# Kernel optimization log

Measured on AMD Instinct MI355X. Metric: run time of the kernel, lower is better.

Reference implementation:

```python
"""One inference step of a hybrid decoder trunk (DEPTH layers) for a prompt group and a sample group sharing weights.

Per layer (parallel gated branches, Griffin/Hawk-style merge):
  h = rmsnorm(x)
  [u_pool | q | k | v | g_a | g_b] = h @ w_in            (one combined input projection)
  A = multi-scale causal pooling mixer on u_pool (4 channel groups, trailing windows 2/4/8/16)
  B = sliding-window GQA (window 128, QK-norm, NoPE, per-head attention sinks) on q, k, v
  x = x + w_out( sigmoid(g_a) * (A @ w_pool_proj) + sigmoid(g_b) * (B @ w_attn_proj) )
  x = x + SwiGLU(rmsnorm(x))

Inputs:
  x_prompt   (BATCH, SEQ, D_MODEL)        positions 0..SEQ-1
  x_sample   (DEC_BATCH, DEC_SEQ, D_MODEL) positions PAST_LEN..PAST_LEN+DEC_SEQ-1
  cache_k, cache_v (DEPTH, DEC_BATCH, W_BUF, N_KV_HEADS, HEAD_DIM): QK-normed keys / values of the
             last W_BUF = min(WINDOW, PAST_LEN) positions (contiguous window buffer, oldest first)
  state_pool (DEPTH, DEC_BATCH, POOL_BUF, POOL_WIDTH): last POOL_BUF pooling-branch input rows
  weights with a leading DEPTH axis.
Returns (y_prompt, y_sample, new_k_prompt, new_v_prompt, new_pool_prompt,
         new_k_sample, new_v_sample, new_pool_sample):
  y_prompt (BATCH, SEQ, D_MODEL); y_sample (DEC_BATCH, DEC_SEQ, D_MODEL)
  new_k_prompt, new_v_prompt (DEPTH, BATCH, W_BUF, N_KV_HEADS, HEAD_DIM)
  new_pool_prompt (DEPTH, BATCH, POOL_BUF, POOL_WIDTH)
  new_k_sample, new_v_sample (DEPTH, DEC_BATCH, W_BUF, N_KV_HEADS, HEAD_DIM)
  new_pool_sample (DEPTH, DEC_BATCH, POOL_BUF, POOL_WIDTH)
"""
import jax, jax.numpy as jnp
from jax import lax
import numpy as np

D_MODEL = 1024
BATCH = 8
SEQ = 2048
DEPTH = 1
DEC_BATCH = 128
DEC_SEQ = 1
PAST_LEN = 8192

POOL_WINDOWS = (2, 4, 8, 16)
POOL_GROUPS = len(POOL_WINDOWS)
POOL_GROUP_WIDTH = 128
POOL_WIDTH = POOL_GROUPS * POOL_GROUP_WIDTH
POOL_BUF = max(POOL_WINDOWS) - 1
N_HEADS = 8
N_KV_HEADS = 2
HEAD_DIM = 64
GROUP = N_HEADS // N_KV_HEADS
Q_WIDTH = N_HEADS * HEAD_DIM
KV_WIDTH = N_KV_HEADS * HEAD_DIM
WINDOW = 128
BLOCK = WINDOW
D_FF = ((8 * D_MODEL + 3 * 256 - 1) // (3 * 256)) * 256
IN_WIDTH = POOL_WIDTH + Q_WIDTH + 2 * KV_WIDTH + 2 * D_MODEL
EPS = 1e-6
NEG = -1e30


def rms_norm(x, g):
    xf = x.astype(jnp.float32)
    y = xf * lax.rsqrt(jnp.mean(xf * xf, axis=-1, keepdims=True) + EPS)
    return (y * g.astype(jnp.float32)).astype(x.dtype)


def split_in(h, w_in, q_norm, k_norm):
    z = h @ w_in
    idx = np.cumsum([POOL_WIDTH, Q_WIDTH, KV_WIDTH, KV_WIDTH, D_MODEL]).tolist()
    u, q, k, v, ga, gb = jnp.split(z, idx, axis=-1)
    lead = z.shape[:-1]
    q = rms_norm(q.reshape(*lead, N_HEADS, HEAD_DIM), q_norm)
    k = rms_norm(k.reshape(*lead, N_KV_HEADS, HEAD_DIM), k_norm)
    v = v.reshape(*lead, N_KV_HEADS, HEAD_DIM)
    return u, q, k, v, ga, gb


def pool_mix(u_ext, pos, mix_w, scale):
    """u_ext: (N, POOL_BUF + T, POOL_WIDTH), the POOL_BUF preceding rows then the T new rows.
    pos: (T,) absolute positions of the new rows. Trailing mean over min(w, pos+1) rows minus the token."""
    n, _, c = u_ext.shape
    t = pos.shape[0]
    uf = u_ext.astype(jnp.float32)
    cs = jnp.concatenate([jnp.zeros((n, 1, c), jnp.float32), jnp.cumsum(uf, axis=1)], axis=1)
    end = cs[:, POOL_BUF + 1:]
    u_new = uf[:, POOL_BUF:]
    outs = []
    for g, w in enumerate(POOL_WINDOWS):
        sl = slice(g * POOL_GROUP_WIDTH, (g + 1) * POOL_GROUP_WIDTH)
        start = cs[:, POOL_BUF + 1 - w: POOL_BUF + 1 - w + t, sl]
        cnt = jnp.minimum(pos + 1, w).astype(jnp.float32)[None, :, None]
        outs.append((end[..., sl] - start) / cnt - u_new[..., sl])
    y = jnp.stack(outs, axis=2).astype(u_ext.dtype)
    y = jnp.einsum("ntgc,gcd->ntgd", y, mix_w).reshape(n, t, POOL_WIDTH)
    return y * scale


def sink_attention(q, k, v, mask, sinks):
    """q: (N, Tq, N_HEADS, D); k, v: (N, Tk, N_KV_HEADS, D); mask broadcastable to (N, KVH, G, Tq, Tk)."""
    n, tq = q.shape[:2]
    qg = q.reshape(n, tq, N_KV_HEADS, GROUP, HEAD_DIM)
    s = jnp.einsum("nqkgd,nskd->nkgqs", qg, k).astype(jnp.float32) * (HEAD_DIM ** -0.5)
    s = jnp.where(mask, s, NEG)
    sink = sinks.astype(jnp.float32).reshape(N_KV_HEADS, GROUP)[None, :, :, None, None]
    m = jnp.maximum(jnp.max(s, axis=-1, keepdims=True), sink)
    p = jnp.exp(s - m)
    denom = jnp.sum(p, axis=-1, keepdims=True) + jnp.exp(sink - m)
    o = jnp.einsum("nkgqs,nskd->nqkgd", (p / denom).astype(v.dtype), v)
    return o.reshape(n, tq, Q_WIDTH)


def merge_branches(y_pool, y_attn, ga, gb, w_pool_proj, w_attn_proj, w_out):
    merged = jax.nn.sigmoid(ga) * (y_pool @ w_pool_proj) + jax.nn.sigmoid(gb) * (y_attn @ w_attn_proj)
    return merged @ w_out


def swiglu(h, w_gate, w_up, w_down):
    return (jax.nn.silu(h @ w_gate) * (h @ w_up)) @ w_down


def prompt_layer(x, w_buf, norm1, w_in, q_norm, k_norm, sinks, pool_mix_w, pool_scale,
                 w_pool_proj, w_attn_proj, w_out, norm2, w_gate, w_up, w_down):
    b, s, _ = x.shape
    h = rms_norm(x, norm1)
    u, q, k, v, ga, gb = split_in(h, w_in, q_norm, k_norm)
    pos = jnp.arange(s)
    u_ext = jnp.concatenate([jnp.zeros((b, POOL_BUF, POOL_WIDTH), u.dtype), u], axis=1)
    y_pool = pool_mix(u_ext, pos, pool_mix_w, pool_scale)
    nb = s // BLOCK
    qb = q.reshape(b * nb, BLOCK, N_HEADS, HEAD_DIM)

    def band(a):
        ab = a.reshape(b, nb, BLOCK, N_KV_HEADS, HEAD_DIM)
        prev = jnp.concatenate([jnp.zeros_like(ab[:, :1]), ab[:, :-1]], axis=1)
        return jnp.concatenate([prev, ab], axis=2).reshape(b * nb, 2 * BLOCK, N_KV_HEADS, HEAD_DIM)

    kk, vv = band(k), band(v)
    blk = jnp.arange(nb)[:, None]
    qpos = blk * BLOCK + jnp.arange(BLOCK)[None, :]
    kpos = (blk - 1) * BLOCK + jnp.arange(2 * BLOCK)[None, :]
    d = qpos[:, :, None] - kpos[:, None, :]
    mask = (kpos[:, None, :] >= 0) & (d >= 0) & (d <= WINDOW)
    mask = jnp.broadcast_to(mask[None], (b, nb, BLOCK, 2 * BLOCK)).reshape(b * nb, 1, 1, BLOCK, 2 * BLOCK)
    y_attn = sink_attention(qb, kk, vv, mask, sinks).reshape(b, s, Q_WIDTH)
    x = x + merge_branches(y_pool, y_attn, ga, gb, w_pool_proj, w_attn_proj, w_out)
    x = x + swiglu(rms_norm(x, norm2), w_gate, w_up, w_down)
    return x, k[:, s - w_buf:], v[:, s - w_buf:], u[:, s - POOL_BUF:]


def sample_layer(x, cache_k, cache_v, state_pool, norm1, w_in, q_norm, k_norm, sinks, pool_mix_w,
                 pool_scale, w_pool_proj, w_attn_proj, w_out, norm2, w_gate, w_up, w_down):
    _, t, _ = x.shape
    w_buf = cache_k.shape[1]
    h = rms_norm(x, norm1)
    u, q, k, v, ga, gb = split_in(h, w_in, q_norm, k_norm)
    pos = PAST_LEN + jnp.arange(t)
    u_ext = jnp.concatenate([state_pool, u], axis=1)
    y_pool = pool_mix(u_ext, pos, pool_mix_w, pool_scale)
    kk = jnp.concatenate([cache_k, k], axis=1)
    vv = jnp.concatenate([cache_v, v], axis=1)
    kpos = jnp.concatenate([PAST_LEN - w_buf + jnp.arange(w_buf), pos])
    d = pos[:, None] - kpos[None, :]
    mask = ((d >= 0) & (d <= WINDOW))[None, None, None]
    y_attn = sink_attention(q, kk, vv, mask, sinks)
    x = x + merge_branches(y_pool, y_attn, ga, gb, w_pool_proj, w_attn_proj, w_out)
    x = x + swiglu(rms_norm(x, norm2), w_gate, w_up, w_down)
    return x, kk[:, -w_buf:], vv[:, -w_buf:], u_ext[:, -POOL_BUF:]


def setup_inputs(seed: int = 0) -> dict:
    key = jax.random.key(seed)
    ks = jax.random.split(key, 20)
    w_buf = min(WINDOW, PAST_LEN)
    f32 = jnp.float32

    def nrm(k, shape, scale):
        return jax.random.normal(k, shape, f32) * scale

    return {
        "x_prompt": nrm(ks[0], (BATCH, SEQ, D_MODEL), 1.0),
        "x_sample": nrm(ks[1], (DEC_BATCH, DEC_SEQ, D_MODEL), 1.0),
        "cache_k": nrm(ks[2], (DEPTH, DEC_BATCH, w_buf, N_KV_HEADS, HEAD_DIM), 1.0),
        "cache_v": nrm(ks[3], (DEPTH, DEC_BATCH, w_buf, N_KV_HEADS, HEAD_DIM), 1.0),
        "state_pool": nrm(ks[4], (DEPTH, DEC_BATCH, POOL_BUF, POOL_WIDTH), 1.0),
        "norm1": 1.0 + nrm(ks[5], (DEPTH, D_MODEL), 0.05),
        "w_in": nrm(ks[6], (DEPTH, D_MODEL, IN_WIDTH), D_MODEL ** -0.5),
        "q_norm": 1.0 + nrm(ks[7], (DEPTH, HEAD_DIM), 0.05),
        "k_norm": 1.0 + nrm(ks[8], (DEPTH, HEAD_DIM), 0.05),
        "sinks": nrm(ks[9], (DEPTH, N_HEADS), 0.5),
        "pool_mix_w": nrm(ks[10], (DEPTH, POOL_GROUPS, POOL_GROUP_WIDTH, POOL_GROUP_WIDTH), POOL_GROUP_WIDTH ** -0.5),
        "pool_scale": 1.0 + nrm(ks[11], (DEPTH, POOL_WIDTH), 0.1),
        "w_pool_proj": nrm(ks[12], (DEPTH, POOL_WIDTH, D_MODEL), POOL_WIDTH ** -0.5),
        "w_attn_proj": nrm(ks[13], (DEPTH, Q_WIDTH, D_MODEL), Q_WIDTH ** -0.5),
        "w_out": nrm(ks[14], (DEPTH, D_MODEL, D_MODEL), D_MODEL ** -0.5),
        "norm2": 1.0 + nrm(ks[15], (DEPTH, D_MODEL), 0.05),
        "w_gate": nrm(ks[16], (DEPTH, D_MODEL, D_FF), D_MODEL ** -0.5),
        "w_up": nrm(ks[17], (DEPTH, D_MODEL, D_FF), D_MODEL ** -0.5),
        "w_down": nrm(ks[18], (DEPTH, D_FF, D_MODEL), D_FF ** -0.5),
    }


def reference(x_prompt, x_sample, cache_k, cache_v, state_pool, norm1, w_in, q_norm, k_norm, sinks,
              pool_mix_w, pool_scale, w_pool_proj, w_attn_proj, w_out, norm2, w_gate, w_up, w_down):
    w_buf = cache_k.shape[2]
    xp, xs = x_prompt, x_sample
    kp, vp, pp, ksn, vsn, psn = [], [], [], [], [], []
    for l in range(DEPTH):
        shared = (norm1[l], w_in[l], q_norm[l], k_norm[l], sinks[l], pool_mix_w[l], pool_scale[l],
                  w_pool_proj[l], w_attn_proj[l], w_out[l], norm2[l], w_gate[l], w_up[l], w_down[l])
        xp, k_l, v_l, p_l = prompt_layer(xp, w_buf, *shared)
        xs, ks_l, vs_l, ps_l = sample_layer(xs, cache_k[l], cache_v[l], state_pool[l], *shared)
        kp.append(k_l); vp.append(v_l); pp.append(p_l)
        ksn.append(ks_l); vsn.append(vs_l); psn.append(ps_l)
    return (xp, xs, jnp.stack(kp), jnp.stack(vp), jnp.stack(pp), jnp.stack(ksn), jnp.stack(vsn), jnp.stack(psn))
```

## Files before the change

kernel.hip:

```cpp
#include <hip/hip_runtime.h>
#include <hip/hip_cooperative_groups.h>
#include <cstdio>
#include <cstdint>
namespace cg = cooperative_groups;

#define LAS __attribute__((address_space(3)))
typedef unsigned short bf16_t;
typedef short bf16x8 __attribute__((ext_vector_type(8)));
typedef short s16x4 __attribute__((ext_vector_type(4)));
typedef float f32x4 __attribute__((ext_vector_type(4)));
typedef float f32x16 __attribute__((ext_vector_type(16)));
typedef unsigned u32x4 __attribute__((ext_vector_type(4)));
typedef unsigned u32x2 __attribute__((ext_vector_type(2)));

constexpr int D = 1024, SEQ = 2048, NB = 8, MP = NB * SEQ, NS = 128, MV = MP + NS, MPAD = 16640;
constexpr int INW = 3328, FF = 2816, PW = 512;
constexpr int ZC_Q = 512, ZC_K = 1024, ZC_V = 1152, ZC_GA = 1280, ZC_GB = 2304;
constexpr float EPS = 1e-6f;
constexpr float LOG2E = 1.4426950408889634f;
constexpr float C2 = 0.125f * LOG2E;
constexpr size_t O_Y = 0, O_KP = 16908288, O_VP = 17039360, O_PP = 17170432, O_KS = 17231872, O_VS = 19329024, O_PS = 21426176;
constexpr size_t MiB = 1u << 20;
constexpr size_t WS_SUMSQ = 0;
constexpr size_t WS_BAR = 1 * MiB, WS_BAR_BYTES = 16384;
constexpr size_t WS_WIN = 2 * MiB, WS_MIX = 9 * MiB, WS_WCAT = 10 * MiB, WS_WOUT = 12 * MiB, WS_WGU = 14 * MiB, WS_WDN = 25 * MiB;
constexpr size_t WS_RA = 32 * MiB;
constexpr size_t WS_RB = 65 * MiB;
constexpr size_t WS_YPRE = 98 * MiB;
constexpr size_t WS_Z = 115 * MiB;
constexpr size_t WS_END = 222 * MiB;
constexpr int LDS_BYTES = 147456;
constexpr int LDS_MISC = 135168;

__device__ __forceinline__ unsigned cvt_pk_bf16(float lo, float hi) { unsigned r; asm("v_cvt_pk_bf16_f32 %0, %1, %2" : "=v"(r) : "v"(lo), "v"(hi)); return r; }
__device__ __forceinline__ float bflo(unsigned u) { return __uint_as_float(u << 16); }
__device__ __forceinline__ float bfhi(unsigned u) { return __uint_as_float(u & 0xffff0000u); }
__device__ __forceinline__ float bf1(bf16_t u) { return __uint_as_float(((unsigned)u) << 16); }
__device__ __forceinline__ float fsigmoid(float x) { return __builtin_amdgcn_rcpf(1.0f + __builtin_amdgcn_exp2f(-x * LOG2E)); }
__device__ __forceinline__ float wave_sum(float v) {
#pragma unroll
    for (int o = 1; o < 64; o <<= 1) v += __shfl_xor(v, o);
    return v;
}
__device__ __forceinline__ float wave_max(float v) {
#pragma unroll
    for (int o = 1; o < 64; o <<= 1) v = fmaxf(v, __shfl_xor(v, o));
    return v;
}
#define LDS_WAIT() asm volatile("s_waitcnt lgkmcnt(0)" ::: "memory")

namespace pg8 {
constexpr int BM = 256, BK = 64, HALF = 128, HTB = HALF * BK * 2, STAGE_BYTES = 8 * HTB, NXCD = 8, WGM = 8;
__host__ __device__ __forceinline__ int lds_byte(int r, int c) { const int st = (r >> 4) * 2 + (c >> 5), rr = r & 15, cc = c & 31, ob = rr * 64 + cc * 2; return st * 1024 + (ob ^ (((ob >> 9) & 1) << 5)); }
__host__ __device__ __forceinline__ void stage_rc(int b, int& R, int& C) { const int st = b / 1024, sb = b % 1024, swz = sb ^ (((sb >> 9) & 1) << 5); R = (st >> 1) * 16 + swz / 64; C = (st & 1) * 32 + (swz % 64) / 2; }
__host__ __device__ __forceinline__ int perm32(int rho) { const int n = rho >> 4, i = rho & 15; return 8 * (i >> 2) + 4 * n + (i & 3); }

struct Unit { int pm, pn; };
struct Gemm { const bf16_t* A; const bf16_t* Bt; int lda, ldb, K, a_pn_bytes, midt; };

struct StaticOrder {
    int nM, nN, nwg, G, c;
    __device__ void init(int M, int N, int G_, int c_) { nM = M / BM; nN = N / BM; nwg = nM * nN; G = G_; c = c_; }
    __device__ bool next(int i, Unit& u) const {
        const long L = (long)i * G + c; if (L >= nwg) return false;
        int wgid = (int)L; { const int q = nwg / NXCD, r = nwg % NXCD, xcd = wgid % NXCD, off = wgid / NXCD; wgid = (xcd < r ? xcd * (q + 1) : r * (q + 1) + (xcd - r) * q) + off; }
        const int nig = WGM * nN, gid = wgid / nig, fm = gid * WGM, gsz = (nM - fm) < WGM ? (nM - fm) : WGM;
        u.pm = fm + ((wgid % nig) % gsz); u.pn = (wgid % nig) / gsz; return true;
    }
};

template <class Epi>
__device__ __forceinline__ void gemm_phase(LAS unsigned char* lds, const Gemm g, const StaticOrder& S, const Epi& E) {
    const int tid = threadIdx.x, wid = __builtin_amdgcn_readfirstlane(tid >> 6), lane = tid & 63, wr = wid >> 2, wc = wid & 3, fr = lane & 15, fq = lane >> 4;
    const int K = g.K, nt = K / BK;
    unsigned voffA[2], voffB[2];
#pragma unroll
    for (int i = 0; i < 2; ++i) { int R, C; stage_rc(tid * 16 + i * 8192, R, C); const int Rb = (R & ~31) + perm32(R & 31);
        voffA[i] = (unsigned)(R * g.lda + C) * 2u; voffB[i] = (unsigned)(Rb * g.ldb + C) * 2u; }
    const size_t kstep = (size_t)(BK * 2);
    const size_t hstepA = (size_t)HALF * g.lda * 2, hstepB = (size_t)HALF * g.ldb * 2;
    const size_t tstepA = 2 * hstepA, tstepB = 2 * hstepB;
    const unsigned ldsw = (unsigned)wid * 1024u;
    const int aoff = lds_byte(wr * 64 + fr, fq * 8), boff = lds_byte(wc * 32 + fr, fq * 8);
#define PG8_SA(b, h) (((b) * 2 + (h)) * HTB)
#define PG8_SB(b, h) ((4 + (b) * 2 + (h)) * HTB)
#define PG8_STAGE(bufoff, gbase, voff) do { _Pragma("unroll") for (int _i = 0; _i < 2; ++_i) \
        __builtin_amdgcn_global_load_lds((const unsigned*)((const char*)(gbase) + (voff)[_i]), (LAS unsigned*)(lds + (bufoff) + ldsw + _i * 8192), 16, 0, 0); } while (0)
#define PG8_LDA(dst, b, h) do { _Pragma("unroll") for (int m = 0; m < 4; ++m) _Pragma("unroll") for (int k = 0; k < 2; ++k) dst[m][k] = *(const LAS bf16x8*)(lds + PG8_SA(b, h) + aoff + m * 2048 + k * 1024); } while (0)
#define PG8_LDB(dst, b, h) do { _Pragma("unroll") for (int n = 0; n < 2; ++n) _Pragma("unroll") for (int k = 0; k < 2; ++k) dst[n][k] = *(const LAS bf16x8*)(lds + PG8_SB(b, h) + boff + n * 2048 + k * 1024); } while (0)
#define PG8_MMA(ai, bj, At, Bt) do { __builtin_amdgcn_s_setprio(1); _Pragma("unroll") for (int m = 0; m < 4; ++m) _Pragma("unroll") for (int n = 0; n < 2; ++n) _Pragma("unroll") for (int k = 0; k < 2; ++k) \
        acc[ai][bj][m][n] = __builtin_amdgcn_mfma_f32_16x16x32_bf16(Bt[n][k], At[m][k], acc[ai][bj][m][n], 0, 0, 0); __builtin_amdgcn_s_setprio(0); } while (0)
#define PG8_WAIT_V(n) asm volatile("s_waitcnt vmcnt(" #n ")" ::: "memory")
#define PG8_WAIT_L(n) asm volatile("s_waitcnt lgkmcnt(" #n ")" ::: "memory")
#define PG8_BAR __builtin_amdgcn_s_barrier()
#define PG8_SCHED __builtin_amdgcn_sched_barrier(0)
    Unit cur, nxt; int ui = 0;
    if (!S.next(0, cur)) return;
    f32x4 acc[2][2][4][2];
#pragma unroll
    for (int a = 0; a < 2; ++a)
#pragma unroll
        for (int b = 0; b < 2; ++b)
#pragma unroll
            for (int m = 0; m < 4; ++m)
#pragma unroll
                for (int n = 0; n < 2; ++n) acc[a][b][m][n] = (f32x4){0.f, 0.f, 0.f, 0.f};
    bf16x8 At[4][2], B0[2][2], B1[2][2];
    const char* cA = (const char*)g.A + (size_t)cur.pm * tstepA + (size_t)cur.pn * g.a_pn_bytes; const char* cB = (const char*)g.Bt + (size_t)cur.pn * tstepB;
    PG8_STAGE(PG8_SB(0, 0), cB, voffB); PG8_STAGE(PG8_SB(0, 1), cB + hstepB, voffB); PG8_STAGE(PG8_SA(0, 0), cA, voffA); PG8_STAGE(PG8_SA(0, 1), cA + hstepA, voffA);
    if (wr == 1) PG8_BAR;
    PG8_WAIT_V(2); PG8_BAR;
    PG8_STAGE(PG8_SB(1, 0), cB + kstep, voffB); PG8_STAGE(PG8_SA(1, 0), cA + kstep, voffA); PG8_STAGE(PG8_SB(1, 1), cB + hstepB + kstep, voffB);
    PG8_WAIT_V(6); PG8_BAR;
    for (;;) {
        const bool has_next = S.next(ui + 1, nxt);
        const char* nA = has_next ? (const char*)g.A + (size_t)nxt.pm * tstepA + (size_t)nxt.pn * g.a_pn_bytes : cA; const char* nB = has_next ? (const char*)g.Bt + (size_t)nxt.pn * tstepB : cB;
#pragma unroll 1
        for (int t = 0; t < nt; t += 2) {
            const bool last = (t == nt - 2);
            if constexpr (Epi::HAS_MID) { if (t == g.midt) { E.mid(acc, cur, wr, wc, fr, fq); } PG8_SCHED; }
            const char* a1 = cA + (size_t)(t + 1) * kstep;
            const char* a2 = last ? nA : cA + (size_t)(t + 2) * kstep; const char* b2 = last ? nB : cB + (size_t)(t + 2) * kstep;
            const char* a3 = a2 + kstep; const char* b3 = b2 + kstep;
            PG8_LDB(B0, 0, 0); PG8_LDB(B1, 0, 1); PG8_SCHED; PG8_LDA(At, 0, 0); PG8_STAGE(PG8_SA(1, 1), a1 + hstepA, voffA);
            PG8_WAIT_V(8); PG8_WAIT_L(0); PG8_BAR; PG8_MMA(0, 0, At, B0); PG8_MMA(0, 1, At, B1); PG8_BAR; PG8_SCHED;
            PG8_LDA(At, 0, 1); PG8_STAGE(PG8_SB(0, 0), b2, voffB); PG8_STAGE(PG8_SB(0, 1), b2 + hstepB, voffB); PG8_STAGE(PG8_SA(0, 0), a2, voffA);
            PG8_WAIT_V(8); PG8_WAIT_L(0); PG8_BAR; PG8_MMA(1, 0, At, B0); PG8_MMA(1, 1, At, B1); PG8_BAR; PG8_SCHED;
            PG8_LDB(B0, 1, 0); PG8_LDB(B1, 1, 1); PG8_SCHED; PG8_LDA(At, 1, 0); PG8_STAGE(PG8_SA(0, 1), a2 + hstepA, voffA);
            PG8_WAIT_V(8); PG8_WAIT_L(0); PG8_BAR; PG8_MMA(0, 0, At, B0); PG8_MMA(0, 1, At, B1); PG8_BAR; PG8_SCHED;
            PG8_LDA(At, 1, 1); PG8_STAGE(PG8_SB(1, 0), b3, voffB); PG8_STAGE(PG8_SB(1, 1), b3 + hstepB, voffB); PG8_STAGE(PG8_SA(1, 0), a3, voffA);
            PG8_WAIT_V(8); PG8_WAIT_L(0); PG8_BAR; PG8_MMA(1, 0, At, B0); PG8_MMA(1, 1, At, B1); PG8_BAR; PG8_SCHED;
        }
        if (wr == 0) PG8_BAR;
        E(acc, cur, wr, wc, fr, fq);
        if (!has_next) break;
#pragma unroll
        for (int a = 0; a < 2; ++a)
#pragma unroll
            for (int b = 0; b < 2; ++b)
#pragma unroll
                for (int m = 0; m < 4; ++m)
#pragma unroll
                    for (int n = 0; n < 2; ++n) acc[a][b][m][n] = (f32x4){0.f, 0.f, 0.f, 0.f};
        cur = nxt; cA = nA; cB = nB; ++ui;
        if (wr == 1) PG8_BAR;
    }
    PG8_WAIT_V(0);
    PG8_BAR;
#undef PG8_SA
#undef PG8_SB
#undef PG8_STAGE
#undef PG8_LDA
#undef PG8_LDB
#undef PG8_MMA
#undef PG8_WAIT_V
#undef PG8_WAIT_L
#undef PG8_BAR
#undef PG8_SCHED
}

typedef f32x4 Acc[2][2][4][2];
__device__ __forceinline__ u32x4 pack8(const f32x4 v0, const f32x4 v1) { u32x4 w; w.x = cvt_pk_bf16(v0[0], v0[1]); w.y = cvt_pk_bf16(v0[2], v0[3]); w.z = cvt_pk_bf16(v1[0], v1[1]); w.w = cvt_pk_bf16(v1[2], v1[3]); return w; }

struct EpiZ {
    static constexpr bool HAS_MID = false;
    bf16_t* Z;
    __device__ __forceinline__ void operator()(Acc& acc, const Unit& u, int wr, int wc, int fr, int fq) const {
        int row0 = u.pm * BM + wr * 64 + fr; asm volatile("" : "+v"(row0)); const int col0 = u.pn * BM + wc * 32 + 8 * fq; const bool sig = u.pn >= 5;
#pragma unroll
        for (int ai = 0; ai < 2; ++ai)
#pragma unroll
            for (int m = 0; m < 4; ++m) { bf16_t* rowp = Z + (size_t)(row0 + ai * HALF + m * 16) * INW + col0;
#pragma unroll
                for (int bj = 0; bj < 2; ++bj) { f32x4 v0 = acc[ai][bj][m][0], v1 = acc[ai][bj][m][1];
                    if (sig) {
#pragma unroll
                        for (int e = 0; e < 4; ++e) { v0[e] = fsigmoid(v0[e]); v1[e] = fsigmoid(v1[e]); } }
                    *(u32x4*)(rowp + bj * HALF) = pack8(v0, v1); } }
    }
};
struct EpiBf {
    static constexpr bool HAS_MID = false;
    bf16_t* O; int ldc;
    __device__ __forceinline__ void operator()(Acc& acc, const Unit& u, int wr, int wc, int fr, int fq) const {
        int row0 = u.pm * BM + wr * 64 + fr; asm volatile("" : "+v"(row0)); const int col0 = u.pn * BM + wc * 32 + 8 * fq;
#pragma unroll
        for (int ai = 0; ai < 2; ++ai)
#pragma unroll
            for (int m = 0; m < 4; ++m) { bf16_t* rowp = O + (size_t)(row0 + ai * HALF + m * 16) * ldc + col0;
#pragma unroll
                for (int bj = 0; bj < 2; ++bj) *(u32x4*)(rowp + bj * HALF) = pack8(acc[ai][bj][m][0], acc[ai][bj][m][1]); }
    }
};
struct EpiMerge {
    static constexpr bool HAS_MID = true;
    const bf16_t* Z; bf16_t* O;
    __device__ __forceinline__ void mid(Acc& acc, const Unit& u, int wr, int wc, int fr, int fq) const {
        int row0 = u.pm * BM + wr * 64 + fr; asm volatile("" : "+v"(row0)); const int col0 = u.pn * BM + wc * 32 + 8 * fq;
#pragma unroll
        for (int ai = 0; ai < 2; ++ai)
#pragma unroll
            for (int m = 0; m < 4; ++m) { const bf16_t* zr = Z + (size_t)(row0 + ai * HALF + m * 16) * INW + col0;
#pragma unroll
                for (int bj = 0; bj < 2; ++bj) { const u32x4 a = *(const u32x4*)(zr + ZC_GA + bj * HALF), b = *(const u32x4*)(zr + ZC_GB + bj * HALF);
#pragma unroll
                    for (int e = 0; e < 4; ++e) { const float r0 = bflo(a[e]) * __builtin_amdgcn_rcpf(bflo(b[e])), r1 = bfhi(a[e]) * __builtin_amdgcn_rcpf(bfhi(b[e]));
                        acc[ai][bj][m][e >> 1][(e & 1) * 2] *= r0; acc[ai][bj][m][e >> 1][(e & 1) * 2 + 1] *= r1; } }
                asm volatile("" ::: "memory"); }
    }
    __device__ __forceinline__ void operator()(Acc& acc, const Unit& u, int wr, int wc, int fr, int fq) const {
        int row0 = u.pm * BM + wr * 64 + fr; asm volatile("" : "+v"(row0)); const int col0 = u.pn * BM + wc * 32 + 8 * fq;
#pragma unroll
        for (int ai = 0; ai < 2; ++ai)
#pragma unroll
            for (int m = 0; m < 4; ++m) { const size_t row = (size_t)(row0 + ai * HALF + m * 16); const bf16_t* zr = Z + row * INW + col0; bf16_t* rowp = O + row * D + col0;
#pragma unroll
                for (int bj = 0; bj < 2; ++bj) { const u32x4 b = *(const u32x4*)(zr + ZC_GB + bj * HALF); f32x4 v0 = acc[ai][bj][m][0], v1 = acc[ai][bj][m][1];
                    v0[0] *= bflo(b[0]); v0[1] *= bfhi(b[0]); v0[2] *= bflo(b[1]); v0[3] *= bfhi(b[1]); v1[0] *= bflo(b[2]); v1[1] *= bfhi(b[2]); v1[2] *= bflo(b[3]); v1[3] *= bfhi(b[3]);
                    *(u32x4*)(rowp + bj * HALF) = pack8(v0, v1); } }
    }
};
struct EpiX1 {
    static constexpr bool HAS_MID = false;
    const float* xp; const float* xs; float* out; bf16_t* X1B; float* sumsq;
    __device__ __forceinline__ void operator()(Acc& acc, const Unit& u, int wr, int wc, int fr, int fq) const {
        int row0 = u.pm * BM + wr * 64 + fr; asm volatile("" : "+v"(row0)); const int col0 = u.pn * BM + wc * 32 + 8 * fq;
#pragma unroll
        for (int ai = 0; ai < 2; ++ai)
#pragma unroll
            for (int m = 0; m < 4; ++m) { const int row = row0 + ai * HALF + m * 16; const bool valid = row < MV;
                const float* xr = (row < MP ? xp + (size_t)row * D : xs + (size_t)(valid ? row - MP : 0) * D) + col0;
                float ss = 0.f;
#pragma unroll
                for (int bj = 0; bj < 2; ++bj) { f32x4 v0 = acc[ai][bj][m][0], v1 = acc[ai][bj][m][1];
                    if (valid) { v0 += *(const f32x4*)(xr + bj * HALF); v1 += *(const f32x4*)(xr + bj * HALF + 4);
                        *(f32x4*)(out + (size_t)row * D + col0 + bj * HALF) = v0; *(f32x4*)(out + (size_t)row * D + col0 + bj * HALF + 4) = v1; }
                    ss += (v0[0] * v0[0] + v0[1] * v0[1]) + (v0[2] * v0[2] + v0[3] * v0[3]) + (v1[0] * v1[0] + v1[1] * v1[1]) + (v1[2] * v1[2] + v1[3] * v1[3]);
                    *(u32x4*)(X1B + (size_t)row * D + col0 + bj * HALF) = pack8(v0, v1); }
                ss += __shfl_xor(ss, 16); ss += __shfl_xor(ss, 32);
                if (fq == 0) atomicAdd(sumsq + row, ss); }
    }
};
struct EpiAct {
    static constexpr bool HAS_MID = false;
    const float* sumsq; bf16_t* ACT;
    __device__ __forceinline__ void operator()(Acc& acc, const Unit& u, int wr, int wc, int fr, int fq) const {
        int row0 = u.pm * BM + wr * 64 + fr; asm volatile("" : "+v"(row0)); const int col0 = u.pn * HALF + wc * 32 + 8 * fq;
#pragma unroll
        for (int ai = 0; ai < 2; ++ai)
#pragma unroll
            for (int m = 0; m < 4; ++m) { const int row = row0 + ai * HALF + m * 16; const float rstd = __builtin_amdgcn_rsqf(sumsq[row] * (1.0f / D) + EPS);
                f32x4 o[2];
#pragma unroll
                for (int n = 0; n < 2; ++n)
#pragma unroll
                    for (int e = 0; e < 4; ++e) { const float gt = acc[ai][0][m][n][e] * rstd, up = acc[ai][1][m][n][e] * rstd; o[n][e] = gt * up * fsigmoid(gt); }
                *(u32x4*)(ACT + (size_t)row * FF + col0) = pack8(o[0], o[1]); }
    }
};
struct EpiY {
    static constexpr bool HAS_MID = false;
    float* out;
    __device__ __forceinline__ void operator()(Acc& acc, const Unit& u, int wr, int wc, int fr, int fq) const {
        int row0 = u.pm * BM + wr * 64 + fr; asm volatile("" : "+v"(row0)); const int col0 = u.pn * BM + wc * 32 + 8 * fq;
#pragma unroll
        for (int ai = 0; ai < 2; ++ai)
#pragma unroll
            for (int m = 0; m < 4; ++m) { const int row = row0 + ai * HALF + m * 16;
                if (row < MV) { float* orow = out + (size_t)row * D + col0;
#pragma unroll
                    for (int bj = 0; bj < 2; ++bj) { const f32x4 a = *(const f32x4*)(orow + bj * HALF), b = *(const f32x4*)(orow + bj * HALF + 4);
                        *(f32x4*)(orow + bj * HALF) = a + acc[ai][bj][m][0]; *(f32x4*)(orow + bj * HALF + 4) = b + acc[ai][bj][m][1]; } } }
    }
};
}

struct SrcPlain { const float* W; int N; __device__ __forceinline__ float operator()(int k, int n) const { return W[(size_t)k * N + n]; } };
struct SrcMix { const float* mix; const float* scale;
    __device__ __forceinline__ float operator()(int kk, int n) const { const int g = n >> 7, j = n & 127; return ((kk >> 7) == (g & 1)) ? mix[((size_t)g * 128 + (kk & 127)) * 128 + j] * scale[n] : 0.f; } };
struct SrcCat { const float* wp; const float* wa;
    __device__ __forceinline__ float operator()(int k, int n) const { return k < 512 ? wp[(size_t)k * D + n] : wa[(size_t)(k - 512) * D + n]; } };
struct SrcGU { const float* wg; const float* wu; const float* nrm;
    __device__ __forceinline__ float operator()(int k, int n) const { const int t = n >> 8, j = n & 255, col = 128 * t + (j & 127); const float* w = (const float*)((uintptr_t)wg + (uintptr_t)(j >> 7) * ((uintptr_t)wu - (uintptr_t)wg)); return w[(size_t)k * FF + col] * nrm[k]; } };

template <class Src>
__device__ __forceinline__ void transpose_item(const Src src, bf16_t* WT, int ldk, int nblk, int item, LAS float* scr, int lane) {
    const int kb = item / nblk, nb = item % nblk, k0 = 64 * kb, n0 = 32 * nb;
#pragma unroll 8
    for (int i = 0; i < 32; ++i) { const int kk = 2 * i + (lane >> 5); scr[kk * 33 + (lane & 31)] = src(k0 + kk, n0 + (lane & 31)); }
    LDS_WAIT();
    const int c = lane & 7;
#pragma unroll
    for (int j = 0; j < 4; ++j) { const int n = (lane >> 3) + 8 * j; const LAS float* s = scr + (8 * c) * 33 + n;
        u32x4 o; o.x = cvt_pk_bf16(s[0 * 33], s[1 * 33]); o.y = cvt_pk_bf16(s[2 * 33], s[3 * 33]); o.z = cvt_pk_bf16(s[4 * 33], s[5 * 33]); o.w = cvt_pk_bf16(s[6 * 33], s[7 * 33]);
        *(u32x4*)(WT + (size_t)(n0 + n) * ldk + k0 + 8 * c) = o; }
    LDS_WAIT();
}

struct Args { const float* in[19]; float* out; unsigned char* ws; int ph_lo, ph_hi; };

template <class Epi>
__device__ __forceinline__ void small_gemm(LAS unsigned char* lds, const bf16_t* A, int lda, const bf16_t* Bt, int ldb, int K, int vcu, int G, const Epi& E) {
    const int tid = threadIdx.x, lane = tid & 63, wave = __builtin_amdgcn_readfirstlane(tid >> 6), fr = lane & 15, fq = lane >> 4, rh = wave & 1, ks = wave >> 1;
    const int kq = K >> 2, nsteps = kq >> 5;
    for (int u = vcu; u < 256; u += G) {
        const int r0 = 32 * (u & 3) + 16 * rh, n0 = 16 * (u >> 2);
        const bf16_t* ap = A + (size_t)(r0 + fr) * lda + ks * kq + 8 * fq; const bf16_t* bp = Bt + (size_t)(n0 + fr) * ldb + ks * kq + 8 * fq;
        f32x4 acc = (f32x4){0.f, 0.f, 0.f, 0.f};
#pragma unroll 8
        for (int s = 0; s < nsteps; ++s) { const bf16x8 af = *(const bf16x8*)(ap + 32 * s), bf = *(const bf16x8*)(bp + 32 * s);
            acc = __builtin_amdgcn_mfma_f32_16x16x32_bf16(bf, af, acc, 0, 0, 0); }
        LAS f32x4* red = (LAS f32x4*)lds;
        red[(ks * 2 + rh) * 64 + lane] = acc;
        __syncthreads();
        if (ks == 0) { const f32x4 p0 = red[(0 * 2 + rh) * 64 + lane], p1 = red[(1 * 2 + rh) * 64 + lane], p2 = red[(2 * 2 + rh) * 64 + lane], p3 = red[(3 * 2 + rh) * 64 + lane];
            E(p0, p1, p2, p3, r0 + fr, n0 + 4 * fq, fq); }
        __syncthreads();
    }
}
struct SEpiMerge { const bf16_t* Z; bf16_t* O;
    __device__ __forceinline__ void operator()(f32x4 p0, f32x4 p1, f32x4 p2, f32x4 p3, int n, int c, int fq) const {
        const bf16_t* zr = Z + (size_t)(MP + n) * INW + c; const u32x2 a = *(const u32x2*)(zr + ZC_GA), b = *(const u32x2*)(zr + ZC_GB);
        const f32x4 pool = p0 + p1, attn = p2 + p3;
        u32x2 w; w.x = cvt_pk_bf16(bflo(a.x) * pool[0] + bflo(b.x) * attn[0], bfhi(a.x) * pool[1] + bfhi(b.x) * attn[1]);
        w.y = cvt_pk_bf16(bflo(a.y) * pool[2] + bflo(b.y) * attn[2], bfhi(a.y) * pool[3] + bfhi(b.y) * attn[3]);
        *(u32x2*)(O + (size_t)(MP + n) * D + c) = w; } };
struct SEpiX1 { const float* xs; float* out; bf16_t* X1B; float* sumsq;
    __device__ __forceinline__ void operator()(f32x4 p0, f32x4 p1, f32x4 p2, f32x4 p3, int n, int c, int fq) const {
        const f32x4 v = *(const f32x4*)(xs + (size_t)n * D + c) + ((p0 + p1) + (p2 + p3));
        *(f32x4*)(out + (size_t)(MP + n) * D + c) = v;
        u32x2 w; w.x = cvt_pk_bf16(v[0], v[1]); w.y = cvt_pk_bf16(v[2], v[3]); *(u32x2*)(X1B + (size_t)(MP + n) * D + c) = w;
        float ss = (v[0] * v[0] + v[1] * v[1]) + (v[2] * v[2] + v[3] * v[3]); ss += __shfl_xor(ss, 16); ss += __shfl_xor(ss, 32);
        if (fq == 0) atomicAdd(sumsq + MP + n, ss); } };
struct SEpiY { float* out;
    __device__ __forceinline__ void operator()(f32x4 p0, f32x4 p1, f32x4 p2, f32x4 p3, int n, int c, int fq) const {
        float* o = out + (size_t)(MP + n) * D + c; *(f32x4*)o = *(const f32x4*)o + ((p0 + p1) + (p2 + p3)); } };


__device__ __forceinline__ int crow(int r, int hi) { return (r & 3) + 8 * (r >> 2) + 4 * hi; }
constexpr int KS_STRIDE = 144, VT_STRIDE = 520, LDS_VT = 256 * KS_STRIDE  , LDS_SMP = 73728;

__device__ __forceinline__ void attn_prompt_unit(const Args& a, LAS unsigned char* lds, int unit) {
    const int tid = threadIdx.x, lane = tid & 63, wave = __builtin_amdgcn_readfirstlane(tid >> 6);
    const int kh = unit & 1, qb = (unit >> 1) & 15, b = unit >> 5;
    const bf16_t* Z = (const bf16_t*)(a.ws + WS_Z); bf16_t* YY = (bf16_t*)(a.ws + WS_RB);
    const float* qnw = a.in[7]; const float* knw = a.in[8]; const float* sinks = a.in[9];
    const size_t rowbase = (size_t)b * SEQ; const int key0 = (qb - 1) * 128;
    {
        const int j = tid >> 1, half = tid & 1, pos = key0 + j; float v[32];
        if (pos >= 0) { const u32x4* src = (const u32x4*)(Z + (rowbase + pos) * INW + ZC_K + kh * 64 + 32 * half);
#pragma unroll
            for (int c = 0; c < 4; ++c) { const u32x4 w = src[c];
#pragma unroll
                for (int e = 0; e < 4; ++e) { v[c * 8 + 2 * e] = bflo(w[e]); v[c * 8 + 2 * e + 1] = bfhi(w[e]); } } }
        else {
#pragma unroll
            for (int i = 0; i < 32; ++i) v[i] = 0.f; }
        float ss = 0.f;
#pragma unroll
        for (int i = 0; i < 32; ++i) ss += v[i] * v[i];
        ss += __shfl_xor(ss, 1);
        const float rstd = __builtin_amdgcn_rsqf(ss * (1.0f / 64) + EPS);
#pragma unroll
        for (int c = 0; c < 8; ++c) { const f32x4 w = *(const f32x4*)(knw + 32 * half + 4 * c);
#pragma unroll
            for (int e = 0; e < 4; ++e) v[4 * c + e] = v[4 * c + e] * rstd * w[e]; }
        LAS u32x4* dst = (LAS u32x4*)(lds + j * KS_STRIDE + 64 * half);
#pragma unroll
        for (int c = 0; c < 4; ++c) { u32x4 w;
#pragma unroll
            for (int e = 0; e < 4; ++e) w[e] = cvt_pk_bf16(v[c * 8 + 2 * e], v[c * 8 + 2 * e + 1]);
            dst[c] = w; }
        if (qb == 15 && j >= 128) { float* o = a.out + O_KP + ((size_t)(b * 128 + (j - 128)) * 2 + kh) * 64 + 32 * half;
#pragma unroll
            for (int c = 0; c < 8; ++c) *(f32x4*)(o + 4 * c) = (f32x4){v[4 * c], v[4 * c + 1], v[4 * c + 2], v[4 * c + 3]}; }
    }
#pragma unroll
    for (int i = 0; i < 4; ++i) { const int c = tid + 512 * i, key = c & 255, dch = c >> 8, pos = key0 + key;
        u32x4 w = (u32x4){0u, 0u, 0u, 0u};
        if (pos >= 0) w = *(const u32x4*)(Z + (rowbase + pos) * INW + ZC_V + kh * 64 + 8 * dch);
        LAS bf16_t* vt = (LAS bf16_t*)(lds + LDS_VT) + key;
#pragma unroll
        for (int e = 0; e < 4; ++e) { vt[(8 * dch + 2 * e) * (VT_STRIDE / 2)] = (bf16_t)(w[e] & 0xffffu); vt[(8 * dch + 2 * e + 1) * (VT_STRIDE / 2)] = (bf16_t)(w[e] >> 16); }
        if (qb == 15 && key >= 128) { float* o = a.out + O_VP + ((size_t)(b * 128 + (key - 128)) * 2 + kh) * 64 + 8 * dch;
            *(f32x4*)o = (f32x4){bflo(w[0]), bfhi(w[0]), bflo(w[1]), bfhi(w[1])}; *(f32x4*)(o + 4) = (f32x4){bflo(w[2]), bfhi(w[2]), bflo(w[3]), bfhi(w[3])}; } }
    __syncthreads();
    const int hq = 4 * kh + (wave >> 1), ql = lane & 31, h = lane >> 5;
    const float sink2 = sinks[hq] * LOG2E;
#pragma unroll 1
    for (int gi = 0; gi < 2; ++gi) {
        const int g = 2 * (wave & 1) + gi; const size_t qrow = rowbase + (size_t)qb * 128 + 32 * g + ql;
        bf16x8 qf[4];
        { float v[32]; const bf16_t* qp = Z + qrow * INW + ZC_Q + hq * 64 + 8 * h;
#pragma unroll
            for (int ds = 0; ds < 4; ++ds) { const u32x4 w = *(const u32x4*)(qp + 16 * ds);
#pragma unroll
                for (int e = 0; e < 4; ++e) { v[ds * 8 + 2 * e] = bflo(w[e]); v[ds * 8 + 2 * e + 1] = bfhi(w[e]); } }
            float ss = 0.f;
#pragma unroll
            for (int i = 0; i < 32; ++i) ss += v[i] * v[i];
            ss += __shfl_xor(ss, 32);
            const float sc = __builtin_amdgcn_rsqf(ss * (1.0f / 64) + EPS) * C2;
#pragma unroll
            for (int ds = 0; ds < 4; ++ds) { const f32x4 w0 = *(const f32x4*)(qnw + 16 * ds + 8 * h), w1 = *(const f32x4*)(qnw + 16 * ds + 8 * h + 4); u32x4 p;
                p.x = cvt_pk_bf16(v[ds * 8 + 0] * sc * w0[0], v[ds * 8 + 1] * sc * w0[1]); p.y = cvt_pk_bf16(v[ds * 8 + 2] * sc * w0[2], v[ds * 8 + 3] * sc * w0[3]);
                p.z = cvt_pk_bf16(v[ds * 8 + 4] * sc * w1[0], v[ds * 8 + 5] * sc * w1[1]); p.w = cvt_pk_bf16(v[ds * 8 + 6] * sc * w1[2], v[ds * 8 + 7] * sc * w1[3]);
                qf[ds] = __builtin_bit_cast(bf16x8, p); } }
        f32x16 sc[5];
#pragma unroll
        for (int i = 0; i < 5; ++i) { f32x16 acc = {};
#pragma unroll
            for (int ds = 0; ds < 4; ++ds) { const bf16x8 kf = *(const LAS bf16x8*)(lds + (32 * (g + i) + ql) * KS_STRIDE + 32 * ds + 16 * h);
                acc = __builtin_amdgcn_mfma_f32_32x32x16_bf16(kf, qf[ds], acc, 0, 0, 0); }
            sc[i] = acc; }
        const int qr = 32 * g + ql; float mx = -1e30f;
#pragma unroll
        for (int i = 0; i < 5; ++i)
#pragma unroll
            for (int r = 0; r < 16; ++r) { const int j = 32 * (g + i) + crow(r, h); const bool valid = (j >= qr) && (j <= qr + 128) && (qb > 0 || j >= 128);
                const float s = valid ? sc[i][r] : -1e30f; sc[i][r] = s; mx = fmaxf(mx, s); }
        mx = fmaxf(mx, __shfl_xor(mx, 32));
        const float mref = fmaxf(mx, sink2); float lsum = 0.f;
#pragma unroll
        for (int i = 0; i < 5; ++i)
#pragma unroll
            for (int r = 0; r < 16; ++r) { const float p = __builtin_amdgcn_exp2f(sc[i][r] - mref); sc[i][r] = p; lsum += p; }
        lsum += __shfl_xor(lsum, 32);
        const float inv = 1.0f / (lsum + __builtin_amdgcn_exp2f(sink2 - mref));
        f32x16 o[2]; o[0] = (f32x16){}; o[1] = (f32x16){};
#pragma unroll
        for (int i = 0; i < 5; ++i)
#pragma unroll
            for (int s2 = 0; s2 < 2; ++s2) { u32x4 pw;
#pragma unroll
                for (int e = 0; e < 4; ++e) pw[e] = cvt_pk_bf16(sc[i][8 * s2 + 2 * e], sc[i][8 * s2 + 2 * e + 1]);
                const bf16x8 pf = __builtin_bit_cast(bf16x8, pw);
#pragma unroll
                for (int dt = 0; dt < 2; ++dt) { const LAS unsigned char* vp = lds + LDS_VT + (32 * dt + ql) * VT_STRIDE + 2 * (32 * (g + i) + 16 * s2 + 4 * h);
                    const u32x2 lo = *(const LAS u32x2*)vp, hi2 = *(const LAS u32x2*)(vp + 16);
                    const u32x4 vw = (u32x4){lo.x, lo.y, hi2.x, hi2.y};
                    o[dt] = __builtin_amdgcn_mfma_f32_32x32x16_bf16(__builtin_bit_cast(bf16x8, vw), pf, o[dt], 0, 0, 0); } }
        bf16_t* yp = YY + qrow * D + 512 + hq * 64 + 4 * h;
#pragma unroll
        for (int dt = 0; dt < 2; ++dt)
#pragma unroll
            for (int rq = 0; rq < 4; ++rq) { u32x2 w; w.x = cvt_pk_bf16(o[dt][4 * rq] * inv, o[dt][4 * rq + 1] * inv); w.y = cvt_pk_bf16(o[dt][4 * rq + 2] * inv, o[dt][4 * rq + 3] * inv);
                *(u32x2*)(yp + 32 * dt + 8 * rq) = w; }
    }
    __syncthreads();
}

__device__ __forceinline__ void attn_sample_unit(const Args& a, LAS unsigned char* lds, int n) {
    const int tid = threadIdx.x, lane = tid & 63, wave = __builtin_amdgcn_readfirstlane(tid >> 6);
    const int hq = wave, kh = wave >> 2;
    const bf16_t* zrow = (const bf16_t*)(a.ws + WS_Z) + (size_t)(MP + n) * INW; bf16_t* YY = (bf16_t*)(a.ws + WS_RB);
    const float* ck = a.in[2] + (size_t)n * 16384; const float* cv = a.in[3] + (size_t)n * 16384;
    LAS float* qs = (LAS float*)(lds + LDS_SMP + wave * 1024); LAS float* ps = qs + 64;
    const float xq = bf1(zrow[ZC_Q + hq * 64 + lane]); const float ssq = wave_sum(xq * xq);
    const float qn = xq * __builtin_amdgcn_rsqf(ssq * (1.0f / 64) + EPS) * a.in[7][lane] * C2;
    const float xk = bf1(zrow[ZC_K + kh * 64 + lane]); const float ssk = wave_sum(xk * xk);
    const float kn = xk * __builtin_amdgcn_rsqf(ssk * (1.0f / 64) + EPS) * a.in[8][lane];
    const float vn = bf1(zrow[ZC_V + kh * 64 + lane]);
    const float s_new = wave_sum(qn * kn);
    if ((wave & 3) == 0) { a.out[O_KS + (size_t)n * 16384 + (127 * 2 + kh) * 64 + lane] = kn; a.out[O_VS + (size_t)n * 16384 + (127 * 2 + kh) * 64 + lane] = vn; }
    qs[lane] = qn; LDS_WAIT();
    float s0 = 0.f, s1 = 0.f;
    { const f32x4* k0 = (const f32x4*)(ck + (size_t)(lane * 2 + kh) * 64); const f32x4* k1 = (const f32x4*)(ck + (size_t)((lane + 64) * 2 + kh) * 64);
#pragma unroll
        for (int c = 0; c < 16; ++c) { const f32x4 q4 = *(const LAS f32x4*)(qs + 4 * c), x0 = k0[c], x1 = k1[c];
            s0 += (q4[0] * x0[0] + q4[1] * x0[1]) + (q4[2] * x0[2] + q4[3] * x0[3]); s1 += (q4[0] * x1[0] + q4[1] * x1[1]) + (q4[2] * x1[2] + q4[3] * x1[3]); } }
    const float sink2 = a.in[9][hq] * LOG2E;
    const float mref = fmaxf(fmaxf(wave_max(fmaxf(s0, s1)), s_new), sink2);
    const float p0 = __builtin_amdgcn_exp2f(s0 - mref), p1 = __builtin_amdgcn_exp2f(s1 - mref), pn = __builtin_amdgcn_exp2f(s_new - mref);
    const float l = wave_sum(p0 + p1) + pn + __builtin_amdgcn_exp2f(sink2 - mref);
    ps[lane] = p0; ps[lane + 64] = p1; LDS_WAIT();
    float o = pn * vn;
#pragma unroll 8
    for (int j = 0; j < 128; ++j) o += ps[j] * cv[(size_t)(j * 2 + kh) * 64 + lane];
    YY[(size_t)(MP + n) * D + 512 + hq * 64 + lane] = (bf16_t)(cvt_pk_bf16(o / l, 0.f) & 0xffffu);
    { const f32x4* sk = (const f32x4*)(ck + 128); const f32x4* sv = (const f32x4*)(cv + 128); f32x4* dk = (f32x4*)(a.out + O_KS + (size_t)n * 16384); f32x4* dv = (f32x4*)(a.out + O_VS + (size_t)n * 16384);
        for (int i = tid; i < 127 * 32; i += 512) { dk[i] = sk[i]; dv[i] = sv[i]; } }
    LDS_WAIT();
}

__device__ __forceinline__ void pool_items(const Args& a, int gtid, int gthreads) {
    const bf16_t* Z = (const bf16_t*)(a.ws + WS_Z); bf16_t* YPRE = (bf16_t*)(a.ws + WS_YPRE); const float* sp = a.in[4];
    for (int it = gtid; it < MV * 64; it += gthreads) {
        const int row = it >> 6, cg8 = it & 63, c0 = 8 * cg8, w = 2 << (cg8 >> 4);
        const u32x4 un = *(const u32x4*)(Z + (size_t)row * INW + c0);
        float u[8], s[8];
#pragma unroll
        for (int e = 0; e < 4; ++e) { u[2 * e] = bflo(un[e]); u[2 * e + 1] = bfhi(un[e]); }
#pragma unroll
        for (int e = 0; e < 8; ++e) s[e] = u[e];
        float rc;
        if (row < MP) {
            const int b = row >> 11, t = row & 2047, cnt = min(w, t + 1); rc = 1.0f / (float)cnt;
            for (int i = 1; i < cnt; ++i) { const u32x4 x = *(const u32x4*)(Z + (size_t)(row - i) * INW + c0);
#pragma unroll
                for (int e = 0; e < 4; ++e) { s[2 * e] += bflo(x[e]); s[2 * e + 1] += bfhi(x[e]); } }
            if (t >= SEQ - 15) { float* o = a.out + O_PP + ((size_t)b * 15 + (t - (SEQ - 15))) * PW + c0;
                *(f32x4*)o = (f32x4){u[0], u[1], u[2], u[3]}; *(f32x4*)(o + 4) = (f32x4){u[4], u[5], u[6], u[7]}; }
        } else {
            const int n = row - MP; rc = 1.0f / (float)w; const float* st = sp + (size_t)n * 15 * PW + c0;
            for (int i = 1; i < w; ++i) { const f32x4 x0 = *(const f32x4*)(st + (size_t)(15 - i) * PW), x1 = *(const f32x4*)(st + (size_t)(15 - i) * PW + 4);
#pragma unroll
                for (int e = 0; e < 4; ++e) { s[e] += x0[e]; s[4 + e] += x1[e]; } }
            float* o = a.out + O_PS + (size_t)n * 15 * PW + c0;
            for (int i = 0; i < 14; ++i) { *(f32x4*)(o + (size_t)i * PW) = *(const f32x4*)(st + (size_t)(i + 1) * PW); *(f32x4*)(o + (size_t)i * PW + 4) = *(const f32x4*)(st + (size_t)(i + 1) * PW + 4); }
            *(f32x4*)(o + 14 * PW) = (f32x4){u[0], u[1], u[2], u[3]}; *(f32x4*)(o + 14 * PW + 4) = (f32x4){u[4], u[5], u[6], u[7]};
        }
        u32x4 y;
#pragma unroll
        for (int e = 0; e < 4; ++e) y[e] = cvt_pk_bf16(s[2 * e] * rc - u[2 * e], s[2 * e + 1] * rc - u[2 * e + 1]);
        *(u32x4*)(YPRE + (size_t)row * PW + c0) = y;
    }
}


#define XB_TMO      128
#define XB_XCNT(j)  (256  + 64 * (j))
#define XB_XSUB(j)  (1280 + 64 * (j))
#define XB_XGEN(j)  (2304 + 64 * (j))
#define XB_TOP      3328
#define XB_TOPGEN   3392
#define XCD_BAR_WORDS 3456
#define XB_SPIN_CAP (1u << 18)
__device__ __forceinline__ unsigned xb_ld(unsigned* p)              { return __hip_atomic_load(p, __ATOMIC_RELAXED, __HIP_MEMORY_SCOPE_AGENT); }
__device__ __forceinline__ unsigned xb_add(unsigned* p, unsigned v) { return __hip_atomic_fetch_add(p, v, __ATOMIC_RELAXED, __HIP_MEMORY_SCOPE_AGENT); }
__device__ __forceinline__ unsigned xb_xcc_id() { return (unsigned)__builtin_amdgcn_s_getreg((3 << 11) | 20) & 0xFu; }
#define XB_SPIN(cond, bar) do { unsigned _sp = 0; while (cond) { __builtin_amdgcn_s_sleep(1); \
    if ((++_sp & 255u) == 0u) { if (xb_ld(&(bar)[XB_TMO])) break; if (_sp > XB_SPIN_CAP) { atomicAdd(&(bar)[XB_TMO], 1u); break; } } } } while (0)
struct XcdBarrier { unsigned* bar; unsigned x; volatile LAS unsigned* st; };
__device__ __forceinline__ XcdBarrier xcd_barrier_post(unsigned* bar, volatile LAS unsigned* st) {
    XcdBarrier b; b.bar = bar; b.x = xb_xcc_id(); b.st = st;
    if (threadIdx.x == 0) (void)xb_add(&bar[XB_XCNT(b.x)], 1u);
    return b;
}
__device__ __forceinline__ void xcd_barrier_complete(unsigned* bar, unsigned x, unsigned& nloc, unsigned& nx) {
    const unsigned G = gridDim.x * gridDim.y * gridDim.z;
    unsigned sum, cnt, mine, sp = 0u;
    for (;;) {
        sum = 0u; cnt = 0u; mine = 0u;
#pragma unroll
        for (unsigned j = 0; j < 16; ++j) { const unsigned c = xb_ld(&bar[XB_XCNT(j)]); sum += c; cnt += (c > 0u) ? 1u : 0u; mine = (j == x) ? c : mine; }
        if (sum == G) break;
        __builtin_amdgcn_s_sleep(1);
        if ((++sp & 255u) == 0u) { if (xb_ld(&bar[XB_TMO])) break; if (sp > XB_SPIN_CAP) { atomicAdd(&bar[XB_TMO], 1u); break; } }
    }
    nloc = mine > 0u ? mine : 1u; nx = cnt > 0u ? cnt : 1u;
}
__device__ __forceinline__ void xcd_barrier(const XcdBarrier& b) {
    asm volatile("s_waitcnt vmcnt(0)" ::: "memory");
    __syncthreads();
    if (threadIdx.x == 0) {
        unsigned* bar = b.bar;
        __builtin_amdgcn_s_waitcnt(0);
        unsigned nloc = b.st[0], nx = b.st[1];
        if (nloc == 0u) { xcd_barrier_complete(bar, b.x, nloc, nx); b.st[0] = nloc; b.st[1] = nx; }
        const unsigned old = xb_add(&bar[XB_XSUB(b.x)], 1u);
        const unsigned gen = old / nloc;
        if (old + 1u == (gen + 1u) * nloc) {
            __builtin_amdgcn_fence(__ATOMIC_RELEASE, "agent");
            asm volatile("s_waitcnt vmcnt(0)" ::: "memory");
            const unsigned og = xb_add(&bar[XB_TOP], 1u);
            const unsigned tg = og / nx;
            if (og + 1u == (tg + 1u) * nx) xb_add(&bar[XB_TOPGEN], 1u);
            else XB_SPIN(xb_ld(&bar[XB_TOPGEN]) == tg, bar);
            __builtin_amdgcn_fence(__ATOMIC_ACQUIRE, "agent");
            xb_add(&bar[XB_XGEN(b.x)], 1u);
            asm volatile("s_waitcnt vmcnt(0)" ::: "memory");
        } else {
            XB_SPIN(xb_ld(&bar[XB_XGEN(b.x)]) == gen, bar);
            __builtin_amdgcn_fence(__ATOMIC_ACQUIRE, "agent");
            asm volatile("s_waitcnt vmcnt(0)" ::: "memory");
        }
    }
    __syncthreads();
}

__global__ void __launch_bounds__(512, 2) fwd_megakernel(Args a) {
    extern __shared__ __attribute__((aligned(16))) unsigned char lds_raw[];
    LAS unsigned char* lds = (LAS unsigned char*)lds_raw;
    cg::grid_group grid = cg::this_grid();
    const int tid = threadIdx.x, lane = tid & 63, wave = __builtin_amdgcn_readfirstlane(tid >> 6);
    const int G = gridDim.x, bx = blockIdx.x;
    const int vcu = (G % 8 == 0) ? (bx % 8) * (G / 8) + bx / 8 : bx;
    unsigned char* ws = a.ws;
    bf16_t* WIN = (bf16_t*)(ws + WS_WIN); bf16_t* WMIX = (bf16_t*)(ws + WS_MIX); bf16_t* WCAT = (bf16_t*)(ws + WS_WCAT); bf16_t* WOUT = (bf16_t*)(ws + WS_WOUT);
    bf16_t* WGU = (bf16_t*)(ws + WS_WGU); bf16_t* WDN = (bf16_t*)(ws + WS_WDN);
    bf16_t* RA = (bf16_t*)(ws + WS_RA); bf16_t* RB = (bf16_t*)(ws + WS_RB); bf16_t* YPRE = (bf16_t*)(ws + WS_YPRE); bf16_t* Z = (bf16_t*)(ws + WS_Z);
    float* SUMSQ = (float*)(ws + WS_SUMSQ);
    const int lo = a.ph_lo, hi = a.ph_hi;
    if (tid < 2) ((volatile LAS unsigned*)(lds + LDS_MISC))[tid] = 0u;
    __syncthreads();
    XcdBarrier xbar = xcd_barrier_post((unsigned*)(ws + WS_BAR), (volatile LAS unsigned*)(lds + LDS_MISC));
    if (hi < 0) grid.sync();
#ifndef PH_MASK
#define PH_MASK 255
#endif
#define IN(k) (((PH_MASK >> (k)) & 1) && lo <= (k) && (k) < hi)
#ifndef DUP_MASK
#define DUP_MASK 0
#endif
#ifndef EXTRA_SYNCS
#define EXTRA_SYNCS 0
#endif
#define REP(k) for (int rep_ = 0; rep_ < 1 + ((DUP_MASK >> (k)) & 1); ++rep_)
#define SEAM(k) do { if (IN(k) && IN((k) + 1)) { xcd_barrier(xbar); for (int xs_ = 0; xs_ < EXTRA_SYNCS; ++xs_) xcd_barrier(xbar); } } while (0)

    if (IN(0)) REP(0) {
        LAS float* scr = (LAS float*)(lds + wave * 16384);
        const int gw = vcu * 8 + wave, NGW = G * 8;
        constexpr int I_IN = 16 * 104, I_MIX = 4 * 16, I_CAT = 16 * 32, I_OUT = 16 * 32, I_GU = 16 * 176, I_DN = 44 * 32;
        constexpr int NITEMS = I_IN + I_MIX + I_CAT + I_OUT + I_GU + I_DN;
        for (int it = gw; it < NITEMS; it += NGW) {
            int r = it;
            if (r < I_IN) { transpose_item(SrcPlain{a.in[6], INW}, WIN, D, 104, r, scr, lane); continue; } r -= I_IN;
            if (r < I_MIX) { transpose_item(SrcMix{a.in[10], a.in[11]}, WMIX, 256, 16, r, scr, lane); continue; } r -= I_MIX;
            if (r < I_CAT) { transpose_item(SrcCat{a.in[12], a.in[13]}, WCAT, D, 32, r, scr, lane); continue; } r -= I_CAT;
            if (r < I_OUT) { transpose_item(SrcPlain{a.in[14], D}, WOUT, D, 32, r, scr, lane); continue; } r -= I_OUT;
            if (r < I_GU) { transpose_item(SrcGU{a.in[16], a.in[17], a.in[15]}, WGU, D, 176, r, scr, lane); continue; } r -= I_GU;
            transpose_item(SrcPlain{a.in[18], D}, WDN, FF, 32, r, scr, lane);
        }
        const float* g1 = a.in[5];
        for (int m = gw; m < MPAD; m += NGW) {
            unsigned long long* o8 = (unsigned long long*)(RA + (size_t)m * D) + lane;
            if (m < MV) {
                const f32x4* xr = (const f32x4*)(m < MP ? a.in[0] + (size_t)m * D : a.in[1] + (size_t)(m - MP) * D) + lane;
                f32x4 v[4]; float s = 0.f;
#pragma unroll
                for (int j = 0; j < 4; ++j) { v[j] = xr[64 * j]; s += (v[j].x * v[j].x + v[j].y * v[j].y) + (v[j].z * v[j].z + v[j].w * v[j].w); }
                const float rstd = __builtin_amdgcn_rsqf(wave_sum(s) * (1.f / D) + EPS);
#pragma unroll
                for (int j = 0; j < 4; ++j) { const f32x4 gg = ((const f32x4*)g1)[lane + 64 * j];
                    o8[64 * j] = (unsigned long long)cvt_pk_bf16(v[j].x * rstd * gg.x, v[j].y * rstd * gg.y) | ((unsigned long long)cvt_pk_bf16(v[j].z * rstd * gg.z, v[j].w * rstd * gg.w) << 32); }
            } else {
#pragma unroll
                for (int j = 0; j < 4; ++j) o8[64 * j] = 0ull;
                unsigned long long* y8 = (unsigned long long*)(RB + (size_t)m * D) + lane;
#pragma unroll
                for (int j = 0; j < 4; ++j) y8[64 * j] = 0ull;
                unsigned long long* p8 = (unsigned long long*)(YPRE + (size_t)m * PW) + lane;
                p8[0] = 0ull; p8[64] = 0ull;
            }
        }
        for (int i = vcu * 512 + tid; i < MPAD; i += G * 512) SUMSQ[i] = 0.f;
    }
    SEAM(0);
    if (IN(1)) REP(1) {
        pg8::Gemm g{RA, WIN, D, D, D, 0, -1}; pg8::StaticOrder S; S.init(MPAD, INW, G, bx);
        pg8::gemm_phase(lds, g, S, pg8::EpiZ{Z});
    }
    SEAM(1);
    if (IN(2)) REP(2) {
        for (int u = vcu; u < 256; u += G) attn_prompt_unit(a, lds, u);
        for (int n = vcu; n < NS; n += G) attn_sample_unit(a, lds, n);
        pool_items(a, vcu * 512 + tid, G * 512);
    }
    SEAM(2);
    if (IN(3)) REP(3) {
        pg8::Gemm g{YPRE, WMIX, PW, 256, 256, 512, -1}; pg8::StaticOrder S; S.init(MPAD, PW, G, bx);
        pg8::gemm_phase(lds, g, S, pg8::EpiBf{RB, D});
    }
    SEAM(3);
    if (IN(4)) REP(4) {
        small_gemm(lds, RB + (size_t)MP * D, D, WCAT, D, D, vcu, G, SEpiMerge{Z, RA});
        pg8::Gemm g{RB, WCAT, D, D, D, 0, 8}; pg8::StaticOrder S; S.init(MP, D, G, bx);
        pg8::gemm_phase(lds, g, S, pg8::EpiMerge{Z, RA});
    }
    SEAM(4);
    if (IN(5)) REP(5) {
        small_gemm(lds, RA + (size_t)MP * D, D, WOUT, D, D, vcu, G, SEpiX1{a.in[1], a.out + O_Y, RB, SUMSQ});
        pg8::Gemm g{RA, WOUT, D, D, D, 0, -1}; pg8::StaticOrder S; S.init(MP, D, G, bx);
        pg8::gemm_phase(lds, g, S, pg8::EpiX1{a.in[0], a.in[1], a.out + O_Y, RB, SUMSQ});
    }
    SEAM(5);
    if (IN(6)) REP(6) {
        pg8::Gemm g{RB, WGU, D, D, D, 0, -1}; pg8::StaticOrder S; S.init(MPAD, 2 * FF, G, bx);
        pg8::gemm_phase(lds, g, S, pg8::EpiAct{SUMSQ, Z});
    }
    SEAM(6);
    if (IN(7)) REP(7) {
        small_gemm(lds, Z + (size_t)MP * FF, FF, WDN, FF, FF, vcu, G, SEpiY{a.out + O_Y});
        pg8::Gemm g{Z, WDN, FF, FF, FF, 0, -1}; pg8::StaticOrder S; S.init(MP, D, G, bx);
        pg8::gemm_phase(lds, g, S, pg8::EpiY{a.out + O_Y});
    }
#undef IN
#undef SEAM
}

#ifndef MK_N_LAUNCHES
#define MK_N_LAUNCHES 1
#endif
extern "C" void kernel_launch(void* const* d_in, const int* in_sizes, int n_in, void* d_out, int out_size, void* d_ws, size_t ws_size, hipStream_t stream) {
    static int grid = 0;
    if (grid == 0) {
        int dev = 0, cus = 0, per_cu = 0;
        if (n_in != 19 || ws_size < WS_END) { fprintf(stderr, "kernel_launch: unexpected inputs (n_in %d, ws %zu)\n", n_in, ws_size); grid = -1; return; }
        hipGetDevice(&dev); hipDeviceGetAttribute(&cus, hipDeviceAttributeMultiprocessorCount, dev);
        if (hipFuncSetAttribute((const void*)fwd_megakernel, hipFuncAttributeMaxDynamicSharedMemorySize, LDS_BYTES) != hipSuccess) { fprintf(stderr, "kernel_launch: hipFuncSetAttribute failed\n"); grid = -1; return; }
        if (hipOccupancyMaxActiveBlocksPerMultiprocessor(&per_cu, (const void*)fwd_megakernel, 512, LDS_BYTES) != hipSuccess || per_cu < 1) { fprintf(stderr, "kernel_launch: occupancy query says %d\n", per_cu); per_cu = 1; }
        (void)hipGetLastError();
        grid = cus * 1;
        if (per_cu < 1) grid = -1;
    }
    if (grid < 0) return;
    if (hipMemsetAsync((char*)d_ws + WS_BAR, 0, WS_BAR_BYTES, stream) != hipSuccess) { fprintf(stderr, "kernel_launch: memset failed\n"); return; }
    Args a{};
    for (int i = 0; i < 19; ++i) a.in[i] = (const float*)d_in[i];
    a.out = (float*)d_out; a.ws = (unsigned char*)d_ws;
#if MK_N_LAUNCHES == 1
    a.ph_lo = 0; a.ph_hi = 8;
    void* args[] = {&a};
    hipError_t e = hipLaunchCooperativeKernel((const void*)fwd_megakernel, dim3(grid), dim3(512), args, LDS_BYTES, stream);
    if (e != hipSuccess) fprintf(stderr, "cooperative launch failed: %s (grid %d)\n", hipGetErrorString(e), grid);
#else
    for (int p = 0; p < 8; ++p) { a.ph_lo = p; a.ph_hi = p + 1; hipLaunchKernelGGL(fwd_megakernel, dim3(grid), dim3(512), LDS_BYTES, stream, a); }
#endif
}
```

Measured before the change: 722.8 us.

## Fuse pooling mixer matmul into pooling pass, split sample attention per KV head

Removes the separate pooling-mix GEMM phase and its YPRE intermediate. Each wave now computes the trailing-window averages for a 32-row, one-group tile from an LDS-staged window and feeds them directly into MFMA against a compact 128-wide per-group mix weight, writing the mixed output into RB. Sample attention is split into two units per sample, one per KV head: half the waves compute attention with a vectorized PV loop while the other half copy the rolled KV cache. The pooling state roll becomes a separate vectorized copy. This cuts one grid barrier and a global round trip, and drops the zero blocks of the block-diagonal mix weight. In exchange it adds more register and LDS pressure in the pool tasks, and the duplicate-pass debug path is reworked inside the GEMM scheduler.

Result: faster. 681.0 us (-5.8%).

```diff
diff --git a/kernel.hip b/kernel.hip
--- a/kernel.hip
+++ b/kernel.hip
@@ -55,14 +55,16 @@
 __host__ __device__ __forceinline__ void stage_rc(int b, int& R, int& C) { const int st = b / 1024, sb = b % 1024, swz = sb ^ (((sb >> 9) & 1) << 5); R = (st >> 1) * 16 + swz / 64; C = (st & 1) * 32 + (swz % 64) / 2; }
 __host__ __device__ __forceinline__ int perm32(int rho) { const int n = rho >> 4, i = rho & 15; return 8 * (i >> 2) + 4 * n + (i & 3); }
 
-struct Unit { int pm, pn; };
+struct Unit { int pm, pn, last; };
 struct Gemm { const bf16_t* A; const bf16_t* Bt; int lda, ldb, K, a_pn_bytes, midt; };
 
 struct StaticOrder {
-    int nM, nN, nwg, G, c;
-    __device__ void init(int M, int N, int G_, int c_) { nM = M / BM; nN = N / BM; nwg = nM * nN; G = G_; c = c_; }
+    int nM, nN, nwg, G, c, per, reps;
+    __device__ void init(int M, int N, int G_, int c_, int reps_ = 1) { nM = M / BM; nN = N / BM; nwg = nM * nN; G = G_; c = c_; per = c < nwg ? (nwg - c + G - 1) / G : 0; reps = reps_; }
     __device__ bool next(int i, Unit& u) const {
-        const long L = (long)i * G + c; if (L >= nwg) return false;
+        if (i >= per * reps) return false;
+        const int pass = i / per; u.last = (pass == reps - 1);
+        const long L = (long)(i - pass * per) * G + c;
         int wgid = (int)L; { const int q = nwg / NXCD, r = nwg % NXCD, xcd = wgid % NXCD, off = wgid / NXCD; wgid = (xcd < r ? xcd * (q + 1) : r * (q + 1) + (xcd - r) * q) + off; }
         const int nig = WGM * nN, gid = wgid / nig, fm = gid * WGM, gsz = (nM - fm) < WGM ? (nM - fm) : WGM;
         u.pm = fm + ((wgid % nig) % gsz); u.pn = (wgid % nig) / gsz; return true;
@@ -224,6 +226,7 @@
     static constexpr bool HAS_MID = false;
     const float* xp; const float* xs; float* out; bf16_t* X1B; float* sumsq;
     __device__ __forceinline__ void operator()(Acc& acc, const Unit& u, int wr, int wc, int fr, int fq) const {
+        if (!u.last) return;
         int row0 = u.pm * BM + wr * 64 + fr; asm volatile("" : "+v"(row0)); const int col0 = u.pn * BM + wc * 32 + 8 * fq;
 #pragma unroll
         for (int ai = 0; ai < 2; ++ai)
@@ -262,6 +265,7 @@
     static constexpr bool HAS_MID = false;
     float* out;
     __device__ __forceinline__ void operator()(Acc& acc, const Unit& u, int wr, int wc, int fr, int fq) const {
+        if (!u.last) return;
         int row0 = u.pm * BM + wr * 64 + fr; asm volatile("" : "+v"(row0)); const int col0 = u.pn * BM + wc * 32 + 8 * fq;
 #pragma unroll
         for (int ai = 0; ai < 2; ++ai)
@@ -277,7 +281,7 @@
 
 struct SrcPlain { const float* W; int N; __device__ __forceinline__ float operator()(int k, int n) const { return W[(size_t)k * N + n]; } };
 struct SrcMix { const float* mix; const float* scale;
-    __device__ __forceinline__ float operator()(int kk, int n) const { const int g = n >> 7, j = n & 127; return ((kk >> 7) == (g & 1)) ? mix[((size_t)g * 128 + (kk & 127)) * 128 + j] * scale[n] : 0.f; } };
+    __device__ __forceinline__ float operator()(int k, int n) const { return mix[((size_t)(n >> 7) * 128 + k) * 128 + (n & 127)] * scale[n]; } };
 struct SrcCat { const float* wp; const float* wa;
     __device__ __forceinline__ float operator()(int k, int n) const { return k < 512 ? wp[(size_t)k * D + n] : wa[(size_t)(k - 512) * D + n]; } };
 struct SrcGU { const float* wg; const float* wu; const float* nrm;
@@ -450,73 +454,140 @@
     __syncthreads();
 }
 
-__device__ __forceinline__ void attn_sample_unit(const Args& a, LAS unsigned char* lds, int n) {
+__device__ __forceinline__ void attn_sample_unit(const Args& a, LAS unsigned char* lds, int su) {
     const int tid = threadIdx.x, lane = tid & 63, wave = __builtin_amdgcn_readfirstlane(tid >> 6);
-    const int hq = wave, kh = wave >> 2;
-    const bf16_t* zrow = (const bf16_t*)(a.ws + WS_Z) + (size_t)(MP + n) * INW; bf16_t* YY = (bf16_t*)(a.ws + WS_RB);
+    const int n = su >> 1, kh = su & 1;
     const float* ck = a.in[2] + (size_t)n * 16384; const float* cv = a.in[3] + (size_t)n * 16384;
-    LAS float* qs = (LAS float*)(lds + LDS_SMP + wave * 1024); LAS float* ps = qs + 64;
-    const float xq = bf1(zrow[ZC_Q + hq * 64 + lane]); const float ssq = wave_sum(xq * xq);
-    const float qn = xq * __builtin_amdgcn_rsqf(ssq * (1.0f / 64) + EPS) * a.in[7][lane] * C2;
-    const float xk = bf1(zrow[ZC_K + kh * 64 + lane]); const float ssk = wave_sum(xk * xk);
-    const float kn = xk * __builtin_amdgcn_rsqf(ssk * (1.0f / 64) + EPS) * a.in[8][lane];
-    const float vn = bf1(zrow[ZC_V + kh * 64 + lane]);
-    const float s_new = wave_sum(qn * kn);
-    if ((wave & 3) == 0) { a.out[O_KS + (size_t)n * 16384 + (127 * 2 + kh) * 64 + lane] = kn; a.out[O_VS + (size_t)n * 16384 + (127 * 2 + kh) * 64 + lane] = vn; }
-    qs[lane] = qn; LDS_WAIT();
-    float s0 = 0.f, s1 = 0.f;
-    { const f32x4* k0 = (const f32x4*)(ck + (size_t)(lane * 2 + kh) * 64); const f32x4* k1 = (const f32x4*)(ck + (size_t)((lane + 64) * 2 + kh) * 64);
-#pragma unroll
-        for (int c = 0; c < 16; ++c) { const f32x4 q4 = *(const LAS f32x4*)(qs + 4 * c), x0 = k0[c], x1 = k1[c];
-            s0 += (q4[0] * x0[0] + q4[1] * x0[1]) + (q4[2] * x0[2] + q4[3] * x0[3]); s1 += (q4[0] * x1[0] + q4[1] * x1[1]) + (q4[2] * x1[2] + q4[3] * x1[3]); } }
-    const float sink2 = a.in[9][hq] * LOG2E;
-    const float mref = fmaxf(fmaxf(wave_max(fmaxf(s0, s1)), s_new), sink2);
-    const float p0 = __builtin_amdgcn_exp2f(s0 - mref), p1 = __builtin_amdgcn_exp2f(s1 - mref), pn = __builtin_amdgcn_exp2f(s_new - mref);
-    const float l = wave_sum(p0 + p1) + pn + __builtin_amdgcn_exp2f(sink2 - mref);
-    ps[lane] = p0; ps[lane + 64] = p1; LDS_WAIT();
-    float o = pn * vn;
-#pragma unroll 8
-    for (int j = 0; j < 128; ++j) o += ps[j] * cv[(size_t)(j * 2 + kh) * 64 + lane];
-    YY[(size_t)(MP + n) * D + 512 + hq * 64 + lane] = (bf16_t)(cvt_pk_bf16(o / l, 0.f) & 0xffffu);
-    { const f32x4* sk = (const f32x4*)(ck + 128); const f32x4* sv = (const f32x4*)(cv + 128); f32x4* dk = (f32x4*)(a.out + O_KS + (size_t)n * 16384); f32x4* dv = (f32x4*)(a.out + O_VS + (size_t)n * 16384);
-        for (int i = tid; i < 127 * 32; i += 512) { dk[i] = sk[i]; dv[i] = sv[i]; } }
+    if (wave < 4) {
+        const int hq = 4 * kh + wave;
+        const bf16_t* zrow = (const bf16_t*)(a.ws + WS_Z) + (size_t)(MP + n) * INW; bf16_t* YY = (bf16_t*)(a.ws + WS_RB);
+        LAS float* qs = (LAS float*)(lds + LDS_SMP + wave * 1024); LAS float* ps = qs + 64;
+        const float xq = bf1(zrow[ZC_Q + hq * 64 + lane]); const float ssq = wave_sum(xq * xq);
+        const float qn = xq * __builtin_amdgcn_rsqf(ssq * (1.0f / 64) + EPS) * a.in[7][lane] * C2;
+        const float xk = bf1(zrow[ZC_K + kh * 64 + lane]); const float ssk = wave_sum(xk * xk);
+        const float kn = xk * __builtin_amdgcn_rsqf(ssk * (1.0f / 64) + EPS) * a.in[8][lane];
+        const float vn = bf1(zrow[ZC_V + kh * 64 + lane]);
+        const float s_new = wave_sum(qn * kn);
+        if (wave == 0) { a.out[O_KS + (size_t)n * 16384 + (127 * 2 + kh) * 64 + lane] = kn; a.out[O_VS + (size_t)n * 16384 + (127 * 2 + kh) * 64 + lane] = vn; }
+        qs[lane] = qn; LDS_WAIT();
+        float s0 = 0.f, s1 = 0.f;
+        { const f32x4* k0 = (const f32x4*)(ck + (size_t)(lane * 2 + kh) * 64); const f32x4* k1 = (const f32x4*)(ck + (size_t)((lane + 64) * 2 + kh) * 64);
+#pragma unroll
+            for (int c = 0; c < 16; ++c) { const f32x4 q4 = *(const LAS f32x4*)(qs + 4 * c), x0 = k0[c], x1 = k1[c];
+                s0 += (q4[0] * x0[0] + q4[1] * x0[1]) + (q4[2] * x0[2] + q4[3] * x0[3]); s1 += (q4[0] * x1[0] + q4[1] * x1[1]) + (q4[2] * x1[2] + q4[3] * x1[3]); } }
+        const float sink2 = a.in[9][hq] * LOG2E;
+        const float mref = fmaxf(fmaxf(wave_max(fmaxf(s0, s1)), s_new), sink2);
+        const float p0 = __builtin_amdgcn_exp2f(s0 - mref), p1 = __builtin_amdgcn_exp2f(s1 - mref), pn = __builtin_amdgcn_exp2f(s_new - mref);
+        const float l = wave_sum(p0 + p1) + pn + __builtin_amdgcn_exp2f(sink2 - mref);
+        ps[lane] = p0; ps[lane + 64] = p1; LDS_WAIT();
+        const int kg = lane >> 4, dc = lane & 15;
+        f32x4 o = (f32x4){0.f, 0.f, 0.f, 0.f};
+#pragma unroll 16
+        for (int j = 0; j < 32; ++j) { const int key = 4 * j + kg; const f32x4 v = *(const f32x4*)(cv + (size_t)(key * 2 + kh) * 64 + 4 * dc); o += v * ps[key]; }
+#pragma unroll
+        for (int e = 0; e < 4; ++e) { o[e] += __shfl_xor(o[e], 16); o[e] += __shfl_xor(o[e], 32); }
+        if (kg == 0) { const f32x4 vn4 = (f32x4){bf1(zrow[ZC_V + kh * 64 + 4 * dc]), bf1(zrow[ZC_V + kh * 64 + 4 * dc + 1]), bf1(zrow[ZC_V + kh * 64 + 4 * dc + 2]), bf1(zrow[ZC_V + kh * 64 + 4 * dc + 3])};
+            const float il = 1.0f / l; const f32x4 r = (o + vn4 * pn) * il;
+            u32x2 w; w.x = cvt_pk_bf16(r[0], r[1]); w.y = cvt_pk_bf16(r[2], r[3]);
+            *(u32x2*)(YY + (size_t)(MP + n) * D + 512 + hq * 64 + 4 * dc) = w; }
+    } else {
+        const int t4 = tid - 256; f32x4 tk[8], tv[8];
+#pragma unroll
+        for (int q = 0; q < 8; ++q) { const int i = t4 + 256 * q, row = i >> 4, c = i & 15; const size_t so = (size_t)((row + 1) * 2 + kh) * 64 + 4 * c;
+            if (i < 127 * 16) { tk[q] = *(const f32x4*)(ck + so); tv[q] = *(const f32x4*)(cv + so); } }
+#pragma unroll
+        for (int q = 0; q < 8; ++q) { const int i = t4 + 256 * q, row = i >> 4, c = i & 15; const size_t dd = (size_t)(row * 2 + kh) * 64 + 4 * c;
+            if (i < 127 * 16) { *(f32x4*)(a.out + O_KS + (size_t)n * 16384 + dd) = tk[q]; *(f32x4*)(a.out + O_VS + (size_t)n * 16384 + dd) = tv[q]; } }
+    }
+    __syncthreads();
+}
+
+constexpr int PL_STRIDE = 272;
+template <int W>
+__device__ __forceinline__ void pool_task(const Args& a, LAS unsigned char* wl, int blk, int g, int lane) {
+    const bf16_t* Z = (const bf16_t*)(a.ws + WS_Z); bf16_t* YY = (bf16_t*)(a.ws + WS_RB); const bf16_t* WM = (const bf16_t*)(a.ws + WS_MIX);
+    const int r0 = 32 * blk, row = lane & 31, h = lane >> 5;
+    f32x16 acc[4];
+#pragma unroll
+    for (int nt = 0; nt < 4; ++nt) acc[nt] = (f32x16){};
+    if (r0 < MP) {
+        const int t0 = r0 & (SEQ - 1), b = r0 >> 11;
+#pragma unroll
+        for (int it = 0; it < 12; ++it) { const int rr = 4 * it + (lane >> 4);
+            if (rr < 47) { u32x4 v = (u32x4){0u, 0u, 0u, 0u};
+                if (t0 > 0 || rr >= 15) v = *(const u32x4*)(Z + (size_t)(r0 - 15 + rr) * INW + 128 * g + 8 * (lane & 15));
+                *(LAS u32x4*)(wl + rr * PL_STRIDE + 16 * (lane & 15)) = v; } }
+        LDS_WAIT();
+        const int t = t0 + row; const float rc = 1.0f / (float)min(W, t + 1);
+#pragma unroll 1
+        for (int ks = 0; ks < 8; ++ks) {
+            const LAS unsigned char* base = wl + (15 + row) * PL_STRIDE + (16 * ks + 8 * h) * 2;
+            float s[8], u[8];
+            { const u32x4 x = *(const LAS u32x4*)base;
+#pragma unroll
+                for (int e = 0; e < 4; ++e) { u[2 * e] = bflo(x[e]); u[2 * e + 1] = bfhi(x[e]); s[2 * e] = u[2 * e]; s[2 * e + 1] = u[2 * e + 1]; } }
+#pragma unroll
+            for (int i = 1; i < W; ++i) { const u32x4 x = *(const LAS u32x4*)(base - i * PL_STRIDE);
+#pragma unroll
+                for (int e = 0; e < 4; ++e) { s[2 * e] += bflo(x[e]); s[2 * e + 1] += bfhi(x[e]); } }
+            u32x4 y;
+#pragma unroll
+            for (int e = 0; e < 4; ++e) y[e] = cvt_pk_bf16(s[2 * e] * rc - u[2 * e], s[2 * e + 1] * rc - u[2 * e + 1]);
+            const bf16x8 af = __builtin_bit_cast(bf16x8, y);
+            if (t >= SEQ - 15) { float* o = a.out + O_PP + ((size_t)b * 15 + (t - (SEQ - 15))) * PW + 128 * g + 16 * ks + 8 * h;
+                *(f32x4*)o = (f32x4){u[0], u[1], u[2], u[3]}; *(f32x4*)(o + 4) = (f32x4){u[4], u[5], u[6], u[7]}; }
+#pragma unroll
+            for (int nt = 0; nt < 4; ++nt) { const bf16x8 bfr = *(const bf16x8*)(WM + (size_t)(128 * g + 32 * nt + row) * 128 + 16 * ks + 8 * h);
+                acc[nt] = __builtin_amdgcn_mfma_f32_32x32x16_bf16(af, bfr, acc[nt], 0, 0, 0); }
+        }
+    } else {
+        const int n = r0 - MP + row; const float* st = a.in[4] + (size_t)n * 15 * PW; float* po = a.out + O_PS + (size_t)n * 15 * PW; const float rc = 1.0f / (float)W;
+#pragma unroll 1
+        for (int ks = 0; ks < 8; ++ks) {
+            const int c0 = 128 * g + 16 * ks + 8 * h;
+            float s[8], u[8];
+            { const u32x4 x = *(const u32x4*)(Z + (size_t)(MP + n) * INW + c0);
+#pragma unroll
+                for (int e = 0; e < 4; ++e) { u[2 * e] = bflo(x[e]); u[2 * e + 1] = bfhi(x[e]); s[2 * e] = u[2 * e]; s[2 * e + 1] = u[2 * e + 1]; } }
+#pragma unroll
+            for (int i = 1; i < W; ++i) { const f32x4 x0 = *(const f32x4*)(st + (size_t)(15 - i) * PW + c0), x1 = *(const f32x4*)(st + (size_t)(15 - i) * PW + c0 + 4);
+#pragma unroll
+                for (int e = 0; e < 4; ++e) { s[e] += x0[e]; s[4 + e] += x1[e]; } }
+            *(f32x4*)(po + 14 * PW + c0) = (f32x4){u[0], u[1], u[2], u[3]}; *(f32x4*)(po + 14 * PW + c0 + 4) = (f32x4){u[4], u[5], u[6], u[7]};
+            u32x4 y;
+#pragma unroll
+            for (int e = 0; e < 4; ++e) y[e] = cvt_pk_bf16(s[2 * e] * rc - u[2 * e], s[2 * e + 1] * rc - u[2 * e + 1]);
+            const bf16x8 af = __builtin_bit_cast(bf16x8, y);
+#pragma unroll
+            for (int nt = 0; nt < 4; ++nt) { const bf16x8 bfr = *(const bf16x8*)(WM + (size_t)(128 * g + 32 * nt + row) * 128 + 16 * ks + 8 * h);
+                acc[nt] = __builtin_amdgcn_mfma_f32_32x32x16_bf16(af, bfr, acc[nt], 0, 0, 0); }
+        }
+    }
+#pragma unroll
+    for (int nt = 0; nt < 4; ++nt)
+#pragma unroll
+        for (int r = 0; r < 16; ++r) YY[(size_t)(r0 + crow(r, h)) * D + 128 * g + 32 * nt + row] = (bf16_t)(cvt_pk_bf16(acc[nt][r], 0.f) & 0xffffu);
     LDS_WAIT();
 }
-
-__device__ __forceinline__ void pool_items(const Args& a, int gtid, int gthreads) {
-    const bf16_t* Z = (const bf16_t*)(a.ws + WS_Z); bf16_t* YPRE = (bf16_t*)(a.ws + WS_YPRE); const float* sp = a.in[4];
-    for (int it = gtid; it < MV * 64; it += gthreads) {
-        const int row = it >> 6, cg8 = it & 63, c0 = 8 * cg8, w = 2 << (cg8 >> 4);
-        const u32x4 un = *(const u32x4*)(Z + (size_t)row * INW + c0);
-        float u[8], s[8];
-#pragma unroll
-        for (int e = 0; e < 4; ++e) { u[2 * e] = bflo(un[e]); u[2 * e + 1] = bfhi(un[e]); }
-#pragma unroll
-        for (int e = 0; e < 8; ++e) s[e] = u[e];
-        float rc;
-        if (row < MP) {
-            const int b = row >> 11, t = row & 2047, cnt = min(w, t + 1); rc = 1.0f / (float)cnt;
-            for (int i = 1; i < cnt; ++i) { const u32x4 x = *(const u32x4*)(Z + (size_t)(row - i) * INW + c0);
-#pragma unroll
-                for (int e = 0; e < 4; ++e) { s[2 * e] += bflo(x[e]); s[2 * e + 1] += bfhi(x[e]); } }
-            if (t >= SEQ - 15) { float* o = a.out + O_PP + ((size_t)b * 15 + (t - (SEQ - 15))) * PW + c0;
-                *(f32x4*)o = (f32x4){u[0], u[1], u[2], u[3]}; *(f32x4*)(o + 4) = (f32x4){u[4], u[5], u[6], u[7]}; }
-        } else {
-            const int n = row - MP; rc = 1.0f / (float)w; const float* st = sp + (size_t)n * 15 * PW + c0;
-            for (int i = 1; i < w; ++i) { const f32x4 x0 = *(const f32x4*)(st + (size_t)(15 - i) * PW), x1 = *(const f32x4*)(st + (size_t)(15 - i) * PW + 4);
-#pragma unroll
-                for (int e = 0; e < 4; ++e) { s[e] += x0[e]; s[4 + e] += x1[e]; } }
-            float* o = a.out + O_PS + (size_t)n * 15 * PW + c0;
-            for (int i = 0; i < 14; ++i) { *(f32x4*)(o + (size_t)i * PW) = *(const f32x4*)(st + (size_t)(i + 1) * PW); *(f32x4*)(o + (size_t)i * PW + 4) = *(const f32x4*)(st + (size_t)(i + 1) * PW + 4); }
-            *(f32x4*)(o + 14 * PW) = (f32x4){u[0], u[1], u[2], u[3]}; *(f32x4*)(o + 14 * PW + 4) = (f32x4){u[4], u[5], u[6], u[7]};
-        }
-        u32x4 y;
-#pragma unroll
-        for (int e = 0; e < 4; ++e) y[e] = cvt_pk_bf16(s[2 * e] * rc - u[2 * e], s[2 * e + 1] * rc - u[2 * e + 1]);
-        *(u32x4*)(YPRE + (size_t)row * PW + c0) = y;
-    }
-}
-
+__device__ __forceinline__ void pool_tasks(const Args& a, LAS unsigned char* lds, int gw, int ngw) {
+    const int lane = threadIdx.x & 63, wave = __builtin_amdgcn_readfirstlane(threadIdx.x >> 6);
+    LAS unsigned char* wl = lds + wave * 16384;
+    constexpr int NT = (MV / 32) * 4, NSB = (NS / 32) * 4;
+    for (int p = 0; p * ngw < NT; ++p) {
+        const int wt = ((gw + p * (ngw >> 1)) % ngw) + p * ngw;
+        if (wt >= NT) continue;
+        const int w2 = wt < NSB ? (MP / 32) * 4 + wt : wt - NSB;
+        const int blk = w2 >> 2, g = w2 & 3;
+        if (g == 0) pool_task<2>(a, wl, blk, 0, lane); else if (g == 1) pool_task<4>(a, wl, blk, 1, lane); else if (g == 2) pool_task<8>(a, wl, blk, 2, lane); else pool_task<16>(a, wl, blk, 3, lane);
+    }
+}
+__device__ __forceinline__ void state_roll(const Args& a, int gtid, int gthreads) {
+    const f32x4* src = (const f32x4*)a.in[4]; f32x4* dst = (f32x4*)(a.out + O_PS);
+    for (int i0 = gtid; i0 < NS * 1792; i0 += 2 * gthreads) { const int i1 = i0 + gthreads; const bool two = i1 < NS * 1792;
+        const int n0 = i0 / 1792, j0 = i0 - n0 * 1792, n1 = two ? i1 / 1792 : 0, j1 = two ? i1 - n1 * 1792 : 0;
+        const f32x4 v0 = src[(size_t)n0 * 1920 + 128 + j0], v1 = src[(size_t)n1 * 1920 + 128 + j1];
+        dst[(size_t)n0 * 1920 + j0] = v0; if (two) dst[(size_t)n1 * 1920 + j1] = v1; }
+}
 
 #define XB_TMO      128
 #define XB_XCNT(j)  (256  + 64 * (j))
@@ -589,7 +660,7 @@
     unsigned char* ws = a.ws;
     bf16_t* WIN = (bf16_t*)(ws + WS_WIN); bf16_t* WMIX = (bf16_t*)(ws + WS_MIX); bf16_t* WCAT = (bf16_t*)(ws + WS_WCAT); bf16_t* WOUT = (bf16_t*)(ws + WS_WOUT);
     bf16_t* WGU = (bf16_t*)(ws + WS_WGU); bf16_t* WDN = (bf16_t*)(ws + WS_WDN);
-    bf16_t* RA = (bf16_t*)(ws + WS_RA); bf16_t* RB = (bf16_t*)(ws + WS_RB); bf16_t* YPRE = (bf16_t*)(ws + WS_YPRE); bf16_t* Z = (bf16_t*)(ws + WS_Z);
+    bf16_t* RA = (bf16_t*)(ws + WS_RA); bf16_t* RB = (bf16_t*)(ws + WS_RB); bf16_t* Z = (bf16_t*)(ws + WS_Z);
     float* SUMSQ = (float*)(ws + WS_SUMSQ);
     const int lo = a.ph_lo, hi = a.ph_hi;
     if (tid < 2) ((volatile LAS unsigned*)(lds + LDS_MISC))[tid] = 0u;
@@ -603,21 +674,25 @@
 #ifndef DUP_MASK
 #define DUP_MASK 0
 #endif
+#ifndef SMALL_REP
+#define SMALL_REP 0
+#endif
 #ifndef EXTRA_SYNCS
 #define EXTRA_SYNCS 0
 #endif
 #define REP(k) for (int rep_ = 0; rep_ < 1 + ((DUP_MASK >> (k)) & 1); ++rep_)
+#define LASTREP(k) (rep_ == ((DUP_MASK >> (k)) & 1))
 #define SEAM(k) do { if (IN(k) && IN((k) + 1)) { xcd_barrier(xbar); for (int xs_ = 0; xs_ < EXTRA_SYNCS; ++xs_) xcd_barrier(xbar); } } while (0)
 
     if (IN(0)) REP(0) {
         LAS float* scr = (LAS float*)(lds + wave * 16384);
         const int gw = vcu * 8 + wave, NGW = G * 8;
-        constexpr int I_IN = 16 * 104, I_MIX = 4 * 16, I_CAT = 16 * 32, I_OUT = 16 * 32, I_GU = 16 * 176, I_DN = 44 * 32;
+        constexpr int I_IN = 16 * 104, I_MIX = 2 * 16, I_CAT = 16 * 32, I_OUT = 16 * 32, I_GU = 16 * 176, I_DN = 44 * 32;
         constexpr int NITEMS = I_IN + I_MIX + I_CAT + I_OUT + I_GU + I_DN;
         for (int it = gw; it < NITEMS; it += NGW) {
             int r = it;
             if (r < I_IN) { transpose_item(SrcPlain{a.in[6], INW}, WIN, D, 104, r, scr, lane); continue; } r -= I_IN;
-            if (r < I_MIX) { transpose_item(SrcMix{a.in[10], a.in[11]}, WMIX, 256, 16, r, scr, lane); continue; } r -= I_MIX;
+            if (r < I_MIX) { transpose_item(SrcMix{a.in[10], a.in[11]}, WMIX, 128, 16, r, scr, lane); continue; } r -= I_MIX;
             if (r < I_CAT) { transpose_item(SrcCat{a.in[12], a.in[13]}, WCAT, D, 32, r, scr, lane); continue; } r -= I_CAT;
             if (r < I_OUT) { transpose_item(SrcPlain{a.in[14], D}, WOUT, D, 32, r, scr, lane); continue; } r -= I_OUT;
             if (r < I_GU) { transpose_item(SrcGU{a.in[16], a.in[17], a.in[15]}, WGU, D, 176, r, scr, lane); continue; } r -= I_GU;
@@ -641,49 +716,43 @@
                 unsigned long long* y8 = (unsigned long long*)(RB + (size_t)m * D) + lane;
 #pragma unroll
                 for (int j = 0; j < 4; ++j) y8[64 * j] = 0ull;
-                unsigned long long* p8 = (unsigned long long*)(YPRE + (size_t)m * PW) + lane;
-                p8[0] = 0ull; p8[64] = 0ull;
             }
         }
         for (int i = vcu * 512 + tid; i < MPAD; i += G * 512) SUMSQ[i] = 0.f;
     }
     SEAM(0);
-    if (IN(1)) REP(1) {
-        pg8::Gemm g{RA, WIN, D, D, D, 0, -1}; pg8::StaticOrder S; S.init(MPAD, INW, G, bx);
+    if (IN(1)) {
+        pg8::Gemm g{RA, WIN, D, D, D, 0, -1}; pg8::StaticOrder S; S.init(MPAD, INW, G, bx, 1 + ((DUP_MASK >> 1) & 1));
         pg8::gemm_phase(lds, g, S, pg8::EpiZ{Z});
     }
     SEAM(1);
     if (IN(2)) REP(2) {
+        state_roll(a, vcu * 512 + tid, G * 512);
         for (int u = vcu; u < 256; u += G) attn_prompt_unit(a, lds, u);
-        for (int n = vcu; n < NS; n += G) attn_sample_unit(a, lds, n);
-        pool_items(a, vcu * 512 + tid, G * 512);
+        for (int su = vcu; su < 2 * NS; su += G) attn_sample_unit(a, lds, su);
+        pool_tasks(a, lds, vcu * 8 + wave, G * 8);
     }
     SEAM(2);
-    if (IN(3)) REP(3) {
-        pg8::Gemm g{YPRE, WMIX, PW, 256, 256, 512, -1}; pg8::StaticOrder S; S.init(MPAD, PW, G, bx);
-        pg8::gemm_phase(lds, g, S, pg8::EpiBf{RB, D});
-    }
-    SEAM(3);
-    if (IN(4)) REP(4) {
-        small_gemm(lds, RB + (size_t)MP * D, D, WCAT, D, D, vcu, G, SEpiMerge{Z, RA});
-        pg8::Gemm g{RB, WCAT, D, D, D, 0, 8}; pg8::StaticOrder S; S.init(MP, D, G, bx);
+    if (IN(4)) {
+        for (int sr_ = 0; sr_ < 1 + SMALL_REP; ++sr_) small_gemm(lds, RB + (size_t)MP * D, D, WCAT, D, D, vcu, G, SEpiMerge{Z, RA});
+        pg8::Gemm g{RB, WCAT, D, D, D, 0, 8}; pg8::StaticOrder S; S.init(MP, D, G, bx, 1 + ((DUP_MASK >> 4) & 1));
         pg8::gemm_phase(lds, g, S, pg8::EpiMerge{Z, RA});
     }
     SEAM(4);
-    if (IN(5)) REP(5) {
+    if (IN(5)) {
         small_gemm(lds, RA + (size_t)MP * D, D, WOUT, D, D, vcu, G, SEpiX1{a.in[1], a.out + O_Y, RB, SUMSQ});
-        pg8::Gemm g{RA, WOUT, D, D, D, 0, -1}; pg8::StaticOrder S; S.init(MP, D, G, bx);
+        pg8::Gemm g{RA, WOUT, D, D, D, 0, -1}; pg8::StaticOrder S; S.init(MP, D, G, bx, 1 + ((DUP_MASK >> 5) & 1));
         pg8::gemm_phase(lds, g, S, pg8::EpiX1{a.in[0], a.in[1], a.out + O_Y, RB, SUMSQ});
     }
     SEAM(5);
-    if (IN(6)) REP(6) {
-        pg8::Gemm g{RB, WGU, D, D, D, 0, -1}; pg8::StaticOrder S; S.init(MPAD, 2 * FF, G, bx);
+    if (IN(6)) {
+        pg8::Gemm g{RB, WGU, D, D, D, 0, -1}; pg8::StaticOrder S; S.init(MPAD, 2 * FF, G, bx, 1 + ((DUP_MASK >> 6) & 1));
         pg8::gemm_phase(lds, g, S, pg8::EpiAct{SUMSQ, Z});
     }
     SEAM(6);
-    if (IN(7)) REP(7) {
+    if (IN(7)) {
         small_gemm(lds, Z + (size_t)MP * FF, FF, WDN, FF, FF, vcu, G, SEpiY{a.out + O_Y});
-        pg8::Gemm g{Z, WDN, FF, FF, FF, 0, -1}; pg8::StaticOrder S; S.init(MP, D, G, bx);
+        pg8::Gemm g{Z, WDN, FF, FF, FF, 0, -1}; pg8::StaticOrder S; S.init(MP, D, G, bx, 1 + ((DUP_MASK >> 7) & 1));
         pg8::gemm_phase(lds, g, S, pg8::EpiY{a.out + O_Y});
     }
 #undef IN
```
